# Optimization experiments

Hardware: AMD Instinct MI355X
Metric: run time of the kernel (lower is better)

Reference implementation:

```python
"""Hybrid bidirectional backbone for a diffusion / flow-matching generator over latent tokens.

Each of DEPTH layers (sandwich RMSNorm around every sub-layer, adaLN shift/scale/gate from SiLU(c)):
  1. half-step SwiGLU FFN (macaron, residual weight 1/2)
  2. parallel head-group token mixing: ONE combined input projection whose columns are
     partitioned among three mixers reading the same normalised input:
       - RG-LRU group (Griffin): centred width-4 depthwise conv, block-diagonal gates,
         forward + backward real-gated linear recurrences (separate gate/decay params), GeLU gate
       - GLA group: chunked gated linear attention with low-rank data-dependent key-dim decay,
         forward + backward (separate decay params), per-head RMSNorm, SiLU output gate
       - RWKV-7 group: token shift (2-D quad shift on the latent grid), data-dependent decay,
         generalised delta-rule matrix state, forward + backward (separate decay / in-context-rate
         params), GroupNorm, bonus term, sigmoid-LoRA output gate
     outputs concatenated over head groups -> ONE output projection
  3. half-step SwiGLU FFN (macaron, residual weight 1/2)
Context tokens run through the same weights, modulated by c_ctx, reading only context; each latent
scan (per mixer, per direction) starts from that direction's final context state.

Inputs: x (BATCH, SEQ, D_MODEL), c (BATCH, D_MODEL), ctx (BATCH, CTX_LEN, D_MODEL), c_ctx (D_MODEL,),
        plus per-layer parameters stacked on a leading DEPTH axis.
Output: latent stream (BATCH, SEQ, D_MODEL).
"""
import math, functools
import jax, jax.numpy as jnp
from jax import lax
import numpy as np

D_MODEL = 1024
BATCH = 8
SEQ = 4096
DEPTH = 4

CTX_LEN = 256
GRID_W = 64
D_FF = 2816
N_MOD = 9
NORM_EPS = 1e-6

RG_W = 256
RG_HEADS = 4
RG_BLK = RG_W // RG_HEADS
RG_CONV = 4
RG_C = 8.0

GLA_HEADS = 4
GLA_DK = 48
GLA_DV = 96
GLA_QK = GLA_HEADS * GLA_DK
GLA_W = GLA_HEADS * GLA_DV
GLA_RANK = 16
GLA_TAU = 16.0
GLA_CHUNK = 64

RW_HEADS = 6
RW_N = 64
RW_W = RW_HEADS * RW_N
RW_DECAY_LORA = 64
RW_AAA_LORA = 64
RW_GATE_LORA = 128
RW_GN_EPS = 64e-5

MIX_W = RG_W + GLA_W + RW_W

RG_SIZES = (RG_W, RG_W)
GLA_SIZES = (GLA_QK, GLA_QK, GLA_W, GLA_W, GLA_RANK, GLA_RANK)
RW_SIZES = (RW_W, RW_W, RW_W, RW_DECAY_LORA, RW_DECAY_LORA,
            RW_AAA_LORA, RW_AAA_LORA, RW_GATE_LORA)
RW_P = sum(RW_SIZES)
IN_SIZES = RG_SIZES + GLA_SIZES + (RW_P,)
P_IN = sum(IN_SIZES)


def split_cols(z, sizes):
    return jnp.split(z, [int(s) for s in np.cumsum(sizes)[:-1]], axis=-1)


def rms_norm(x, g, eps=NORM_EPS):
    xf = x.astype(jnp.float32)
    y = xf * lax.rsqrt(jnp.mean(xf * xf, axis=-1, keepdims=True) + eps)
    return (y * g.astype(jnp.float32)).astype(x.dtype)


def modulate(h, shift, scale):
    return h * (1 + scale) + shift


def adaln(cvec, w, b):
    m = jax.nn.silu(cvec) @ w + b
    return m.reshape(cvec.shape[:-1] + (N_MOD, D_MODEL))


def swiglu(h, w1, w3, w2):
    return (jax.nn.silu(h @ w1) * (h @ w3)) @ w2


def ffn_sublayer(h, shift, scale, gate, g_pre, g_post, w1, w3, w2):
    y = swiglu(modulate(rms_norm(h, g_pre), shift, scale), w1, w3, w2)
    return h + 0.5 * gate * rms_norm(y, g_post)


def grid_quad_shift(x, rows):
    B, T, C = x.shape
    g = x.reshape(B, rows, GRID_W, C // 4, 4)
    left = jnp.pad(g[:, :, :-1, :, 0], ((0, 0), (0, 0), (1, 0), (0, 0)))
    right = jnp.pad(g[:, :, 1:, :, 1], ((0, 0), (0, 0), (0, 1), (0, 0)))
    up = jnp.pad(g[:, :-1, :, :, 2], ((0, 0), (1, 0), (0, 0), (0, 0)))
    down = jnp.pad(g[:, 1:, :, :, 3], ((0, 0), (0, 1), (0, 0), (0, 0)))
    return jnp.stack([left, right, up, down], axis=-1).reshape(B, T, C)


def seq_bi_shift(x):
    B, T, C = x.shape
    g = x.reshape(B, T, C // 2, 2)
    prev = jnp.pad(g[:, :-1, :, 0], ((0, 0), (1, 0), (0, 0)))
    nxt = jnp.pad(g[:, 1:, :, 1], ((0, 0), (0, 1), (0, 0)))
    return jnp.stack([prev, nxt], axis=-1).reshape(B, T, C)


def depthwise_conv_centred(x, w, b):
    C = x.shape[-1]
    lo = RG_CONV // 2
    y = lax.conv_general_dilated(x, w[:, None, :].astype(x.dtype), window_strides=(1,),
                                 padding=[(lo, RG_CONV - 1 - lo)],
                                 dimension_numbers=('NWC', 'WIO', 'NWC'),
                                 feature_group_count=C)
    return y + b


def linear_scan(a, b, h0):
    b = b.at[:, 0].add(a[:, 0] * h0)
    def combine(l, r):
        return l[0] * r[0], r[0] * l[1] + r[1]
    _, h = lax.associative_scan(combine, (a, b), axis=1)
    return h


def rglru_direction(xc, ga_w, ga_b, gx_w, gx_b, lam, h0):
    B, T, _ = xc.shape
    xh = xc.reshape(B, T, RG_HEADS, RG_BLK)
    r = jax.nn.sigmoid(jnp.einsum('bthi,hij->bthj', xh, ga_w).reshape(B, T, RG_W) + ga_b)
    i = jax.nn.sigmoid(jnp.einsum('bthi,hij->bthj', xh, gx_w).reshape(B, T, RG_W) + gx_b)
    log_a = -RG_C * r * jax.nn.softplus(-lam)
    a = jnp.exp(log_a)
    mult = jnp.sqrt(-jnp.expm1(2.0 * log_a))
    return linear_scan(a, mult * (i * xc), h0)


def rglru_mixer(xb, gb, conv_w, conv_b, ga_w, ga_b, gx_w, gx_b, lam, h0_f, h0_b):
    xc = depthwise_conv_centred(xb, conv_w, conv_b)
    hf = rglru_direction(xc, ga_w[0], ga_b[0], gx_w[0], gx_b[0], lam[0], h0_f)
    hb = rglru_direction(jnp.flip(xc, 1), ga_w[1], ga_b[1], gx_w[1], gx_b[1], lam[1], h0_b)
    y = (hf + jnp.flip(hb, 1)) * jax.nn.gelu(gb)
    return y, (hf[:, -1], hb[:, -1])


def gla_chunked(q, k, v, log_a, S0):
    B, T, H, _ = q.shape
    DV = v.shape[-1]
    n = T // GLA_CHUNK
    def to_chunks(t):
        return t.reshape(B, n, GLA_CHUNK, H, t.shape[-1]).transpose(1, 0, 3, 2, 4)
    qc, kc, vc, gc = (to_chunks(t) for t in (q, k, v, log_a))
    causal = jnp.tril(jnp.ones((GLA_CHUNK, GLA_CHUNK), dtype=bool))

    def step(S, inp):
        qi, ki, vi, gi = inp
        bcum = jnp.cumsum(gi, axis=2)
        o_inter = jnp.einsum('bhcd,bhde->bhce', qi * jnp.exp(bcum), S)
        diff = bcum[:, :, :, None, :] - bcum[:, :, None, :, :]
        decay = jnp.exp(jnp.where(causal[:, :, None], diff, -jnp.inf))
        A = jnp.einsum('bhid,bhjd,bhijd->bhij', qi, ki, decay)
        o = o_inter + jnp.einsum('bhij,bhje->bhie', A, vi)
        b_last = bcum[:, :, -1:, :]
        S_new = (jnp.exp(b_last[:, :, 0, :])[..., None] * S
                 + jnp.einsum('bhcd,bhce->bhde', ki * jnp.exp(b_last - bcum), vi))
        return S_new, o

    S_fin, o = lax.scan(step, S0, (qc, kc, vc, gc))
    o = o.transpose(1, 0, 3, 2, 4).reshape(B, T, H, DV)
    return o, S_fin


def gla_mixer(q, k, v, og, al_f, al_b, alpha_w2, alpha_b, norm_w, S0_f, S0_b):
    B, T, _ = q.shape
    q = q.reshape(B, T, GLA_HEADS, GLA_DK) * (GLA_DK ** -0.5)
    k = k.reshape(B, T, GLA_HEADS, GLA_DK)
    v = v.reshape(B, T, GLA_HEADS, GLA_DV)
    def log_alpha(lr, w2, b):
        return (jax.nn.log_sigmoid(lr @ w2 + b) / GLA_TAU).reshape(B, T, GLA_HEADS, GLA_DK)
    o_f, S_f = gla_chunked(q, k, v, log_alpha(al_f, alpha_w2[0], alpha_b[0]), S0_f)
    flip = lambda t: jnp.flip(t, 1)
    o_b, S_b = gla_chunked(flip(q), flip(k), flip(v),
                           flip(log_alpha(al_b, alpha_w2[1], alpha_b[1])), S0_b)
    o = rms_norm(o_f + flip(o_b), norm_w)
    y = o.reshape(B, T, GLA_W) * jax.nn.silu(og)
    return y, (S_f, S_b)


def rwkv7_scan(r, w, k, v, a, b, S0):
    def step(S, inp):
        rt, wt, kt, vt, at, bt = inp
        sa = jnp.einsum('bhvk,bhk->bhv', S, at)
        S = S * wt[:, :, None, :] + sa[..., None] * bt[:, :, None, :] + vt[..., None] * kt[:, :, None, :]
        return S, jnp.einsum('bhvk,bhk->bhv', S, rt)
    xs = tuple(jnp.moveaxis(t, 1, 0) for t in (r, w, k, v, a, b))
    S_fin, y = lax.scan(step, S0, xs)
    return jnp.moveaxis(y, 0, 1), S_fin


def rwkv7_mixer(feats, shift_fn, mu, w0, w2, a0, a2, g2, k_k, k_a, r_k, ln_w, ln_b, S0_f, S0_b):
    feats = feats + mu * (shift_fn(feats) - feats)
    r, k, v, wl_f, wl_b, al_f, al_b, gl = split_cols(feats, RW_SIZES)
    B, T, _ = r.shape
    heads = lambda t: t.reshape(B, T, RW_HEADS, RW_N)
    kk = heads(k * k_k)
    kk = kk / jnp.maximum(jnp.linalg.norm(kk, axis=-1, keepdims=True), 1e-12)

    def direction(wl, al, d, S0, reverse):
        log_w = -jax.nn.softplus(-(w0[d] + jnp.tanh(wl) @ w2[d])) - 0.5
        decay = jnp.exp(-jnp.exp(log_w))
        a = jax.nn.sigmoid(a0[d] + al @ a2[d])
        kd = k * (1 + (a - 1) * k_a)
        ins = [heads(r), heads(decay), heads(kd), heads(v), -kk, kk * heads(a)]
        if reverse:
            ins = [jnp.flip(t, 1) for t in ins]
        y, S = rwkv7_scan(*ins, S0)
        if reverse:
            y = jnp.flip(y, 1)
        bonus = jnp.sum(heads(r) * heads(kd) * r_k, axis=-1, keepdims=True) * heads(v)
        return y, bonus, S

    y_f, bonus_f, S_f = direction(wl_f, al_f, 0, S0_f, False)
    y_b, bonus_b, S_b = direction(wl_b, al_b, 1, S0_b, True)
    y = y_f + y_b
    mean = jnp.mean(y, axis=-1, keepdims=True)
    var = jnp.mean(jnp.square(y - mean), axis=-1, keepdims=True)
    y = ((y - mean) * lax.rsqrt(var + RW_GN_EPS)).reshape(B, T, RW_W) * ln_w + ln_b
    y = y + (bonus_f + bonus_b).reshape(B, T, RW_W)
    g = jax.nn.sigmoid(gl) @ g2
    return y * g, (S_f, S_b)


def token_mixer(z, shift_fn, states, mp):
    z = z.astype(jnp.float32)
    xb, gb, q, k, v, og, al_f, al_b, rw = split_cols(z, IN_SIZES)
    y_rg, st_rg = rglru_mixer(xb, gb, mp['rg_conv_w'], mp['rg_conv_b'], mp['rg_gate_a_w'],
                              mp['rg_gate_a_b'], mp['rg_gate_x_w'], mp['rg_gate_x_b'],
                              mp['rg_lambda'], states[0], states[1])
    y_gla, st_gla = gla_mixer(q, k, v, og, al_f, al_b, mp['gla_alpha_w2'], mp['gla_alpha_b'],
                              mp['gla_norm'], states[2], states[3])
    y_rw, st_rw = rwkv7_mixer(rw, shift_fn, mp['rw_mu'], mp['rw_w0'], mp['rw_w2'], mp['rw_a0'],
                              mp['rw_a2'], mp['rw_g2'], mp['rw_k_k'], mp['rw_k_a'], mp['rw_r_k'],
                              mp['rw_ln_w'], mp['rw_ln_b'], states[4], states[5])
    y = jnp.concatenate([y_rg, y_gla, y_rw], axis=-1)
    return y, st_rg + st_gla + st_rw


def setup_inputs(seed: int = 0) -> dict:
    key = jax.random.key(seed)
    ks = iter(jax.random.split(key, 48))
    nrm = lambda shape, s: s * jax.random.normal(next(ks), shape, jnp.float32)
    uni = lambda shape, lo, hi: jax.random.uniform(next(ks), shape, jnp.float32, lo, hi)
    logit = lambda p: jnp.log(p) - jnp.log1p(-p)
    L, D = DEPTH, D_MODEL
    return {
        "x": nrm((BATCH, SEQ, D), 1.0),
        "c": nrm((BATCH, D), 1.0),
        "ctx": nrm((BATCH, CTX_LEN, D), 1.0),
        "c_ctx": nrm((D,), 1.0),
        "w_mod": nrm((L, D, N_MOD * D), 0.5 * D ** -0.5),
        "b_mod": nrm((L, N_MOD * D), 0.02),
        "norm_pre": 1.0 + nrm((L, 3, D), 0.02),
        "norm_post": 1.0 + nrm((L, 3, D), 0.02),
        "ffn_w1": nrm((L, 2, D, D_FF), D ** -0.5),
        "ffn_w3": nrm((L, 2, D, D_FF), D ** -0.5),
        "ffn_w2": nrm((L, 2, D_FF, D), D_FF ** -0.5),
        "w_in": nrm((L, D, P_IN), D ** -0.5),
        "w_out": nrm((L, MIX_W, D), MIX_W ** -0.5),
        "rg_conv_w": nrm((L, RG_CONV, RG_W), RG_CONV ** -0.5),
        "rg_conv_b": nrm((L, RG_W), 0.02),
        "rg_gate_a_w": nrm((L, 2, RG_HEADS, RG_BLK, RG_BLK), RG_BLK ** -0.5),
        "rg_gate_a_b": nrm((L, 2, RG_W), 0.02),
        "rg_gate_x_w": nrm((L, 2, RG_HEADS, RG_BLK, RG_BLK), RG_BLK ** -0.5),
        "rg_gate_x_b": nrm((L, 2, RG_W), 0.02),
        "rg_lambda": logit(uni((L, 2, RG_W), 0.9, 0.999)),
        "gla_alpha_w2": nrm((L, 2, GLA_RANK, GLA_QK), GLA_RANK ** -0.5),
        "gla_alpha_b": nrm((L, 2, GLA_QK), 0.1),
        "gla_norm": 1.0 + nrm((L, GLA_DV), 0.02),
        "rw_mu": uni((L, RW_P), 0.0, 1.0),
        "rw_w0": uni((L, 2, RW_W), -6.0, -1.0),
        "rw_w2": nrm((L, 2, RW_DECAY_LORA, RW_W), 0.5 * RW_DECAY_LORA ** -0.5),
        "rw_a0": nrm((L, 2, RW_W), 0.1),
        "rw_a2": nrm((L, 2, RW_AAA_LORA, RW_W), 0.5 * RW_AAA_LORA ** -0.5),
        "rw_g2": nrm((L, RW_GATE_LORA, RW_W), RW_GATE_LORA ** -0.5),
        "rw_k_k": 0.85 + nrm((L, RW_W), 0.02),
        "rw_k_a": 1.0 + nrm((L, RW_W), 0.02),
        "rw_r_k": nrm((L, RW_HEADS, RW_N), 0.1),
        "rw_ln_w": 1.0 + nrm((L, RW_W), 0.02),
        "rw_ln_b": nrm((L, RW_W), 0.02),
    }


def reference(x, c, ctx, c_ctx, w_mod, b_mod, norm_pre, norm_post, ffn_w1, ffn_w3, ffn_w2,
              w_in, w_out, rg_conv_w, rg_conv_b, rg_gate_a_w, rg_gate_a_b, rg_gate_x_w,
              rg_gate_x_b, rg_lambda, gla_alpha_w2, gla_alpha_b, gla_norm, rw_mu, rw_w0, rw_w2,
              rw_a0, rw_a2, rw_g2, rw_k_k, rw_k_a, rw_r_k, rw_ln_w, rw_ln_b):
    f32 = jnp.float32
    B = x.shape[0]
    rows = x.shape[1] // GRID_W
    lat_shift = functools.partial(grid_quad_shift, rows=rows)
    zero_states = ((jnp.zeros((B, RG_W), f32),) * 2
                   + (jnp.zeros((B, GLA_HEADS, GLA_DK, GLA_DV), f32),) * 2
                   + (jnp.zeros((B, RW_HEADS, RW_N, RW_N), f32),) * 2)
    h, hc = x, ctx
    for l in range(DEPTH):
        last = l == DEPTH - 1
        m_lat = jnp.moveaxis(adaln(c, w_mod[l], b_mod[l]), 1, 0)[:, :, None, :]
        m_ctx = adaln(c_ctx, w_mod[l], b_mod[l])
        mp = {
            'rg_conv_w': rg_conv_w[l], 'rg_conv_b': rg_conv_b[l],
            'rg_gate_a_w': rg_gate_a_w[l], 'rg_gate_a_b': rg_gate_a_b[l],
            'rg_gate_x_w': rg_gate_x_w[l], 'rg_gate_x_b': rg_gate_x_b[l],
            'rg_lambda': rg_lambda[l],
            'gla_alpha_w2': gla_alpha_w2[l], 'gla_alpha_b': gla_alpha_b[l], 'gla_norm': gla_norm[l],
            'rw_mu': rw_mu[l], 'rw_w0': rw_w0[l], 'rw_w2': rw_w2[l], 'rw_a0': rw_a0[l],
            'rw_a2': rw_a2[l], 'rw_g2': rw_g2[l], 'rw_k_k': rw_k_k[l], 'rw_k_a': rw_k_a[l],
            'rw_r_k': rw_r_k[l], 'rw_ln_w': rw_ln_w[l], 'rw_ln_b': rw_ln_b[l],
        }
        h = ffn_sublayer(h, m_lat[0], m_lat[1], m_lat[2], norm_pre[l, 0], norm_post[l, 0],
                         ffn_w1[l, 0], ffn_w3[l, 0], ffn_w2[l, 0])
        hc = ffn_sublayer(hc, m_ctx[0], m_ctx[1], m_ctx[2], norm_pre[l, 0], norm_post[l, 0],
                          ffn_w1[l, 0], ffn_w3[l, 0], ffn_w2[l, 0])
        zc = modulate(rms_norm(hc, norm_pre[l, 1]), m_ctx[3], m_ctx[4]) @ w_in[l]
        yc, ctx_states = token_mixer(zc, seq_bi_shift, zero_states, mp)
        z = modulate(rms_norm(h, norm_pre[l, 1]), m_lat[3], m_lat[4]) @ w_in[l]
        y, _ = token_mixer(z, lat_shift, ctx_states, mp)
        h = h + m_lat[5] * rms_norm(y.astype(h.dtype) @ w_out[l], norm_post[l, 1])
        h = ffn_sublayer(h, m_lat[6], m_lat[7], m_lat[8], norm_pre[l, 2], norm_post[l, 2],
                         ffn_w1[l, 1], ffn_w3[l, 1], ffn_w2[l, 1])
        if not last:
            hc = hc + m_ctx[5] * rms_norm(yc.astype(hc.dtype) @ w_out[l], norm_post[l, 1])
            hc = ffn_sublayer(hc, m_ctx[6], m_ctx[7], m_ctx[8], norm_pre[l, 2], norm_post[l, 2],
                              ffn_w1[l, 1], ffn_w3[l, 1], ffn_w2[l, 1])
    return h
```

## Files before the change

### kernel.hip

```cpp
#include <hip/hip_runtime.h>
#include <hip/hip_cooperative_groups.h>
#include <cstdio>
namespace cg = cooperative_groups;

typedef unsigned short u16;
using bf16x8 = __attribute__((ext_vector_type(8))) short;
using f32x4 = __attribute__((ext_vector_type(4))) float;

#define DEV __device__ __forceinline__

constexpr int NLAT = 32768, NCTXR = 2048, NT = 34816;
constexpr int DM = 1024, DFF = 2816, PIN = 3232, PINP = 3328;
constexpr int Z1W = 1696, Z2W = 1536;
constexpr int NTHREADS = 512;
constexpr size_t SMEM_BYTES = 131072;

constexpr size_t OFF_MOD = 0;
constexpr size_t SZ_MOD = 4ull * 9 * 9216 * 4;
constexpr size_t OFF_HC = OFF_MOD + SZ_MOD;
constexpr size_t SZ_HC = 2048ull * 1024 * 4;
constexpr size_t OFF_INVN = OFF_HC + SZ_HC;
constexpr size_t SZ_INVN = (size_t)NT * 8 * 4;
constexpr size_t OFF_WB = OFF_INVN + SZ_INVN;
constexpr size_t SZ_WB = 5632ull * 1024 * 2 + 1024ull * 2816 * 2;
constexpr size_t OFF_XN = OFF_WB + SZ_WB;
constexpr size_t SZ_XN = (size_t)NT * 1024 * 2;
constexpr size_t OFF_Y = OFF_XN + SZ_XN;
constexpr size_t SZ_Y = SZ_XN;
constexpr size_t OFF_AR = OFF_Y + SZ_Y;
constexpr size_t SZ_384 = (size_t)NT * 384 * 2;
constexpr size_t SZ_256 = (size_t)NT * 256 * 2;
constexpr size_t SZ_192 = (size_t)NT * 192 * 2;
constexpr size_t AR_Z1 = 0;
constexpr size_t AR_Z2 = AR_Z1 + (size_t)NT * Z1W * 2;
constexpr size_t AR_RWP = AR_Z2 + (size_t)NT * Z2W * 2;
constexpr size_t AR_LA = AR_RWP + 7 * SZ_384;
constexpr size_t SZ_AR = AR_LA + 2 * SZ_192;
constexpr size_t WS_TOTAL = OFF_AR + SZ_AR;
constexpr size_t WB_W13T = 0;
constexpr size_t WB_W2T = 5632ull * 1024 * 2;
constexpr size_t WB_WINT = 0;
constexpr size_t WB_WOUTT = WB_WINT + 3328ull * 1024 * 2;
constexpr size_t WB_RWW2T = WB_WOUTT + 1024ull * 1024 * 2;
constexpr size_t WB_RWA2T = WB_RWW2T + 2ull * 384 * 64 * 2;
constexpr size_t WB_RWG2T = WB_RWA2T + 2ull * 384 * 64 * 2;
constexpr size_t WB_RGGT = WB_RWG2T + 384ull * 128 * 2;
constexpr size_t WB_GLAT = WB_RGGT + 16ull * 64 * 64 * 2;

struct Params {
  const float *x, *c, *ctx, *c_ctx, *w_mod, *b_mod, *norm_pre, *norm_post, *ffn_w1, *ffn_w3, *ffn_w2, *w_in, *w_out,
      *rg_conv_w, *rg_conv_b, *rg_gate_a_w, *rg_gate_a_b, *rg_gate_x_w, *rg_gate_x_b, *rg_lambda,
      *gla_alpha_w2, *gla_alpha_b, *gla_norm, *rw_mu, *rw_w0, *rw_w2, *rw_a0, *rw_a2, *rw_g2, *rw_k_k, *rw_k_a,
      *rw_r_k, *rw_ln_w, *rw_ln_b;
  float* out;
  char* ws;
};

extern __shared__ __attribute__((aligned(16))) char g_smem[];

DEV const float* kparg(int off) {
  const char __attribute__((address_space(4)))* kp =
      (const char __attribute__((address_space(4)))*)__builtin_amdgcn_kernarg_segment_ptr();
  return *(const float* volatile const __attribute__((address_space(4)))*)(kp + off);
}
#define KP(name) kparg((int)__builtin_offsetof(Params, name))
#define KWS ((char*)kparg((int)__builtin_offsetof(Params, ws)))
#define KOUT ((float*)kparg((int)__builtin_offsetof(Params, out)))
struct PTag {};

DEV int my_tid() {
  int t = threadIdx.x;
  asm volatile("" : "+v"(t));
  return t;
}
DEV int my_bid() {
  int b = blockIdx.x;
  asm volatile("" : "+s"(b));
  return b;
}
DEV float bf2f(u16 u) { return __uint_as_float(((unsigned)u) << 16); }
DEV u16 f2bf(float f) {
  unsigned u = __float_as_uint(f);
  u += 0x7fffu + ((u >> 16) & 1u);
  return (u16)(u >> 16);
}
DEV unsigned pack2(float a, float b) { return (unsigned)f2bf(a) | ((unsigned)f2bf(b) << 16); }
DEV float lo2f(unsigned u) { return __uint_as_float(u << 16); }
DEV float hi2f(unsigned u) { return __uint_as_float(u & 0xffff0000u); }
DEV float wave_sum(float v) {
#pragma unroll
  for (int o = 32; o > 0; o >>= 1) v += __shfl_xor(v, o, 64);
  return v;
}
DEV float sigmoidf_(float x) { return 1.f / (1.f + __expf(-x)); }
DEV float siluf_(float x) { return x / (1.f + __expf(-x)); }
DEV float log_sigmoidf_(float x) { return fminf(x, 0.f) - log1pf(__expf(-fabsf(x))); }
template <int CTRL>
DEV float dpp_f(float x) {
  return __int_as_float(__builtin_amdgcn_update_dpp(0, __float_as_int(x), CTRL, 0xf, 0xf, true));
}
DEV float quad_sum(float x) {
  x += dpp_f<0xB1>(x);
  x += dpp_f<0x4E>(x);
  return x;
}
DEV float oct_sum(float x) {
  x = quad_sum(x);
  x += dpp_f<0x141>(x);
  return x;
}
DEV int seq_row(int b, int dir, int s) {
  if (s < 256) {
    int t = dir ? 255 - s : s;
    return NLAT + b * 256 + t;
  }
  int t = s - 256;
  t = dir ? 4095 - t : t;
  return b * 4096 + t;
}

DEV void phase_adaln(PTag p) {
  const int ltid = my_tid();
  const int lbid = my_bid();
  (void)ltid; (void)lbid;
  float* sc = (float*)g_smem;
  float* red = sc + 9 * 1024;
  float* mod = (float*)(KWS + OFF_MOD);
  const int tid = ltid;
  for (int i = tid; i < 9 * 1024; i += NTHREADS) {
    int m = i >> 10, k = i & 1023;
    float v = (m < 8) ? KP(c)[m * 1024 + k] : KP(c_ctx)[k];
    sc[i] = siluf_(v);
  }
  __syncthreads();
  for (int job = lbid; job < 256; job += gridDim.x) {
    int l = job >> 6, j0 = (job & 63) * 144;
    const float* W = KP(w_mod) + (size_t)l * 1024 * 9216;
    int cgp = tid % 36, ig = tid / 36;
    if (tid < 504) {
      float acc[9][4];
#pragma unroll
      for (int m = 0; m < 9; ++m)
#pragma unroll
        for (int q = 0; q < 4; ++q) acc[m][q] = 0.f;
#pragma unroll 4
      for (int i = ig; i < 1024; i += 14) {
        float4 w4 = *(const float4*)(W + (size_t)i * 9216 + j0 + cgp * 4);
#pragma unroll
        for (int m = 0; m < 9; ++m) {
          float s = sc[m * 1024 + i];
          acc[m][0] += s * w4.x;
          acc[m][1] += s * w4.y;
          acc[m][2] += s * w4.z;
          acc[m][3] += s * w4.w;
        }
      }
#pragma unroll
      for (int m = 0; m < 9; ++m)
#pragma unroll
        for (int q = 0; q < 4; ++q) red[(ig * 9 + m) * 144 + cgp * 4 + q] = acc[m][q];
    }
    __syncthreads();
    for (int o = tid; o < 9 * 144; o += NTHREADS) {
      int m = o / 144, cc = o % 144;
      float s = KP(b_mod)[l * 9216 + j0 + cc];
#pragma unroll
      for (int g = 0; g < 14; ++g) s += red[(g * 9 + m) * 144 + cc];
      mod[(size_t)(l * 9 + m) * 9216 + j0 + cc] = s;
    }
    __syncthreads();
  }
}

DEV void conv_job(const float* srcA, const float* srcB, int interleave, int ld, int Kvalid, int Nvalid, u16* dst,
                  int Kdst, int Ndst, int& tb) {
  const int ltid = my_tid();
  const int lbid = my_bid();
  (void)ltid; (void)lbid;
  float* tile = (float*)g_smem;
  const int tid = ltid;
  int tk = (Kdst + 63) / 64, nt = (Ndst / 64) * tk;
  int G = gridDim.x;
  int start = (((int)lbid - (tb % G)) % G + G) % G;
  for (int t = start; t < nt; t += G) {
    int nn0 = (t / tk) * 64, k0 = (t % tk) * 64;
    int nl = tid & 63, nn = nn0 + nl;
    const float* src;
    int col;
    bool nv;
    if (interleave) {
      int g = nn >> 5, w = nn & 31;
      col = g * 16 + (w & 15);
      src = (w < 16) ? srcA : srcB;
      nv = true;
    } else {
      col = nn;
      src = srcA;
      nv = nn < Nvalid;
    }
#pragma unroll
    for (int pass = 0; pass < 8; ++pass) {
      int kk = pass * 8 + (tid >> 6);
      int k = k0 + kk;
      float v = (nv && k < Kvalid) ? src[(size_t)k * ld + col] : 0.f;
      tile[nl * 65 + kk] = v;
    }
    __syncthreads();
    {
      int nl2 = tid >> 3, kc = tid & 7;
      int k = k0 + kc * 8;
      if (k < Kdst) {
        const float* tp = tile + nl2 * 65 + kc * 8;
        uint4 o;
        o.x = pack2(tp[0], tp[1]);
        o.y = pack2(tp[2], tp[3]);
        o.z = pack2(tp[4], tp[5]);
        o.w = pack2(tp[6], tp[7]);
        *(uint4*)(dst + (size_t)(nn0 + nl2) * Kdst + k) = o;
      }
    }
    __syncthreads();
  }
  tb += nt;
}

DEV void conv_ffn(PTag p, int l, int f) {
  int tb = 0;
  u16* wb = (u16*)(KWS + OFF_WB);
  size_t o13 = ((size_t)(l * 2 + f)) * 1024 * 2816;
  conv_job(KP(ffn_w1) + o13, KP(ffn_w3) + o13, 1, 2816, 1024, 5632, (u16*)((char*)wb + WB_W13T), 1024, 5632, tb);
  conv_job(KP(ffn_w2) + o13, nullptr, 0, 1024, 2816, 1024, (u16*)((char*)wb + WB_W2T), 2816, 1024, tb);
}
DEV void conv_mixer(PTag p, int l) {
  int tb = 0;
  char* wb = KWS + OFF_WB;
  conv_job(KP(w_in) + (size_t)l * 1024 * PIN, nullptr, 0, PIN, 1024, PIN, (u16*)(wb + WB_WINT), 1024, PINP, tb);
  conv_job(KP(w_out) + (size_t)l * 1024 * 1024, nullptr, 0, 1024, 1024, 1024, (u16*)(wb + WB_WOUTT), 1024, 1024, tb);
  for (int d = 0; d < 2; ++d) {
    conv_job(KP(rw_w2) + (size_t)(l * 2 + d) * 64 * 384, nullptr, 0, 384, 64, 384, (u16*)(wb + WB_RWW2T) + d * 384 * 64, 64,
             384, tb);
    conv_job(KP(rw_a2) + (size_t)(l * 2 + d) * 64 * 384, nullptr, 0, 384, 64, 384, (u16*)(wb + WB_RWA2T) + d * 384 * 64, 64,
             384, tb);
    conv_job(KP(gla_alpha_w2) + (size_t)(l * 2 + d) * 16 * 192, nullptr, 0, 192, 16, 192, (u16*)(wb + WB_GLAT) + d * 192 * 32,
             32, 192, tb);
    for (int h = 0; h < 4; ++h) {
      conv_job(KP(rg_gate_a_w) + (size_t)((l * 2 + d) * 4 + h) * 4096, nullptr, 0, 64, 64, 64,
               (u16*)(wb + WB_RGGT) + ((d * 2 + 0) * 4 + h) * 4096, 64, 64, tb);
      conv_job(KP(rg_gate_x_w) + (size_t)((l * 2 + d) * 4 + h) * 4096, nullptr, 0, 64, 64, 64,
               (u16*)(wb + WB_RGGT) + ((d * 2 + 1) * 4 + h) * 4096, 64, 64, tb);
    }
  }
  conv_job(KP(rw_g2) + (size_t)l * 128 * 384, nullptr, 0, 384, 128, 384, (u16*)(wb + WB_RWG2T), 128, 384, tb);
}

DEV void phase_rows(PTag p, int init, int has_y, const float* gpost, const float* mod_gate, float coef,
                    int has_next, const float* gpre, const float* mod_shift, const float* mod_scale, int Mrows) {
  const int ltid = my_tid();
  const int lbid = my_bid();
  (void)ltid; (void)lbid;
  const int lane = ltid & 63;
  const int gw = lbid * 8 + (ltid >> 6), nw = gridDim.x * 8;
  float* hc = (float*)(KWS + OFF_HC);
  const u16* Y = (const u16*)(KWS + OFF_Y);
  u16* XN = (u16*)(KWS + OFF_XN);
  for (int row = gw; row < Mrows; row += nw) {
    int m = row < NLAT ? (row >> 12) : 8;
    float* hp = row < NLAT ? KOUT + (size_t)row * 1024 : hc + (size_t)(row - NLAT) * 1024;
    float4 h[4];
    if (init) {
      const float* src = row < NLAT ? KP(x) + (size_t)row * 1024 : KP(ctx) + (size_t)(row - NLAT) * 1024;
#pragma unroll
      for (int i = 0; i < 4; ++i) h[i] = ((const float4*)src)[lane + 64 * i];
    } else {
#pragma unroll
      for (int i = 0; i < 4; ++i) h[i] = ((const float4*)hp)[lane + 64 * i];
    }
    if (has_y) {
      float4 y[4];
      float ss = 0.f;
#pragma unroll
      for (int i = 0; i < 4; ++i) {
        uint2 u = ((const uint2*)(Y + (size_t)row * 1024))[lane + 64 * i];
        y[i].x = lo2f(u.x); y[i].y = hi2f(u.x); y[i].z = lo2f(u.y); y[i].w = hi2f(u.y);
        ss += y[i].x * y[i].x + y[i].y * y[i].y + y[i].z * y[i].z + y[i].w * y[i].w;
      }
      ss = wave_sum(ss);
      float rs = rsqrtf(ss * (1.f / 1024.f) + 1e-6f) * coef;
#pragma unroll
      for (int i = 0; i < 4; ++i) {
        float4 g = ((const float4*)(mod_gate + (size_t)m * 9216))[lane + 64 * i];
        float4 gp = ((const float4*)gpost)[lane + 64 * i];
        h[i].x += g.x * (y[i].x * rs * gp.x);
        h[i].y += g.y * (y[i].y * rs * gp.y);
        h[i].z += g.z * (y[i].z * rs * gp.z);
        h[i].w += g.w * (y[i].w * rs * gp.w);
      }
    }
    if (init || has_y) {
#pragma unroll
      for (int i = 0; i < 4; ++i) ((float4*)hp)[lane + 64 * i] = h[i];
    }
    if (has_next) {
      float ss = 0.f;
#pragma unroll
      for (int i = 0; i < 4; ++i) ss += h[i].x * h[i].x + h[i].y * h[i].y + h[i].z * h[i].z + h[i].w * h[i].w;
      ss = wave_sum(ss);
      float rs = rsqrtf(ss * (1.f / 1024.f) + 1e-6f);
#pragma unroll
      for (int i = 0; i < 4; ++i) {
        float4 gp = ((const float4*)gpre)[lane + 64 * i];
        float4 sh = ((const float4*)(mod_shift + (size_t)m * 9216))[lane + 64 * i];
        float4 scl = ((const float4*)(mod_scale + (size_t)m * 9216))[lane + 64 * i];
        float a = (h[i].x * rs * gp.x) * (1.f + scl.x) + sh.x;
        float b = (h[i].y * rs * gp.y) * (1.f + scl.y) + sh.y;
        float c = (h[i].z * rs * gp.z) * (1.f + scl.z) + sh.z;
        float d = (h[i].w * rs * gp.w) * (1.f + scl.w) + sh.w;
        uint2 o;
        o.x = pack2(a, b);
        o.y = pack2(c, d);
        ((uint2*)(XN + (size_t)row * 1024))[lane + 64 * i] = o;
      }
    }
  }
}

constexpr int BM = 256, BK = 64, HALF = 128, HT = HALF * BK;
DEV int lds_byte(int r, int c) {
  int st = (r >> 4) * 2 + (c >> 5), rr = r & 15, cc = c & 31, ob = rr * 64 + cc * 2;
  return st * 1024 + (ob ^ (((ob >> 9) & 1) << 5));
}
DEV void stage_rc(int b, int& R, int& C) {
  int st = b / 1024, sb = b % 1024, swz = sb ^ (((sb >> 9) & 1) << 5);
  R = (st >> 1) * 16 + swz / 64;
  C = (st & 1) * 32 + (swz % 64) / 2;
}
enum { EPI_UP = 0, EPI_Y = 1, EPI_Z = 2 };

template <int K, int EPI>
DEV void gemm_phase(const u16* __restrict__ A, const u16* __restrict__ Bt, int M, int N, u16* __restrict__ O0,
                    u16* __restrict__ O1) {
  const int ltid = my_tid();
  const int lbid = my_bid();
  (void)ltid; (void)lbid;
  u16* shm = (u16*)g_smem;
#define SA(b, h) (shm + ((b) * 2 + (h)) * HT)
#define SB(b, h) (shm + (4 + (b) * 2 + (h)) * HT)
#define STAGE(P, GB, kc)                                                                                        \
  do {                                                                                                           \
    __builtin_amdgcn_global_load_lds((const unsigned*)((const char*)(GB) + vb0 + (kc) * (BK * 2)),              \
                                     (unsigned*)((char*)(P) + wbase), 16, 0, 0);                                 \
    __builtin_amdgcn_global_load_lds((const unsigned*)((const char*)(GB) + vb1 + (kc) * (BK * 2)),              \
                                     (unsigned*)((char*)(P) + wbase + 8192), 16, 0, 0);                          \
  } while (0)
#define LDA(dst, b, h)                                                                                 \
  for (int m = 0; m < 4; ++m)                                                                          \
    for (int k = 0; k < 2; ++k)                                                                        \
  dst[m][k] = *reinterpret_cast<const bf16x8*>(aBase + (((b) * 2 + (h)) * 16384 + m * 2048 + k * 1024))
#define LDB(dst, b, h)                                                                                 \
  for (int n = 0; n < 2; ++n)                                                                          \
    for (int k = 0; k < 2; ++k)                                                                        \
  dst[n][k] = *reinterpret_cast<const bf16x8*>(bBase + (((b) * 2 + (h)) * 16384 + n * 2048 + k * 1024))
#define MMA(ai, bj, At_, Bt_)                                                                          \
  do {                                                                                                 \
    __builtin_amdgcn_s_setprio(1);                                                                     \
    for (int m = 0; m < 4; ++m)                                                                        \
      for (int n = 0; n < 2; ++n)                                                                      \
        for (int k = 0; k < 2; ++k)                                                                    \
          acc[ai][bj][m][n] =                                                                          \
              __builtin_amdgcn_mfma_f32_16x16x32_bf16(At_[m][k], Bt_[n][k], acc[ai][bj][m][n], 0, 0, 0); \
    __builtin_amdgcn_s_setprio(0);                                                                     \
  } while (0)
#define WAIT_V(n) asm volatile("s_waitcnt vmcnt(" #n ")" ::: "memory")
#define WAIT_L(n) asm volatile("s_waitcnt lgkmcnt(" #n ")" ::: "memory")
#define BAR __builtin_amdgcn_s_barrier()
#define SCHED __builtin_amdgcn_sched_barrier(0)

  const int tid = ltid;
  const int tid16 = tid * 16;
  unsigned off0, off1;
  {
    int r, c;
    stage_rc(tid16, r, c);
    off0 = (unsigned)(r * K + c) * 2u;
    stage_rc(tid16 + 8192, r, c);
    off1 = (unsigned)(r * K + c) * 2u;
  }
  const int wbase = __builtin_amdgcn_readfirstlane(tid >> 6) * 1024;
  const int wid = tid >> 6, lane = tid & 63, wr = wid >> 2, wc = wid & 3, fr = lane & 15, fq = lane >> 4;
  const int nM = M / BM, nN = N / BM, nwg = nM * nN;
  constexpr int nt = K / BK;
  const int lo_ = lds_byte(fr, fq * 8);
  const char* aBase = (const char*)g_smem + wr * 8192 + lo_;
  const char* bBase = (const char*)g_smem + 65536 + wc * 4096 + lo_;
  constexpr int WGM = 8;
  for (int tix = lbid; tix < nwg; tix += gridDim.x) {
    int wgid = tix;
    {
      int q = nwg / 8, r = nwg % 8, xcd = wgid % 8, off = wgid / 8;
      wgid = (xcd < r ? xcd * (q + 1) : r * (q + 1) + (xcd - r) * q) + off;
    }
    int nig = WGM * nN, gid = wgid / nig, fm = gid * WGM, gsz = min(nM - fm, WGM);
    int pm = fm + ((wgid % nig) % gsz), pn = (wgid % nig) / gsz, brow = pm * BM, bcol = pn * BM;
    f32x4 acc[2][2][4][2];
#pragma unroll
    for (int a = 0; a < 2; ++a)
#pragma unroll
      for (int b = 0; b < 2; ++b)
#pragma unroll
        for (int m = 0; m < 4; ++m)
#pragma unroll
          for (int n = 0; n < 2; ++n) acc[a][b][m][n] = f32x4{0.f, 0.f, 0.f, 0.f};
    bf16x8 At[4][2], B0[2][2], B1[2][2];
    const u16* gA0 = A + (size_t)brow * K;
    const u16* gA1 = gA0 + (size_t)HALF * K;
    const u16* gB0 = Bt + (size_t)bcol * K;
    const u16* gB1 = gB0 + (size_t)HALF * K;
    unsigned vb0 = off0, vb1 = off1;
    STAGE(SB(0, 0), gB0, 0);
    STAGE(SA(0, 0), gA0, 0);
    STAGE(SB(0, 1), gB1, 0);
    STAGE(SA(0, 1), gA1, 0);
    if (wr == 1) BAR;
    WAIT_V(4);
    BAR;
    STAGE(SB(1, 0), gB0, 1);
    STAGE(SA(1, 0), gA0, 1);
    STAGE(SB(1, 1), gB1, 1);
    WAIT_V(6);
    BAR;
#pragma unroll 1
    for (int t = 0; t < nt - 2; t += 2, vb0 += 2 * BK * 2, vb1 += 2 * BK * 2) {
      LDB(B0, 0, 0); SCHED; LDA(At, 0, 0); STAGE(SA(1, 1), gA1, 1);
      WAIT_L(8); BAR; WAIT_L(0); MMA(0, 0, At, B0); BAR; SCHED;
      LDB(B1, 0, 1); STAGE(SB(0, 0), gB0, 2);
      BAR; WAIT_L(0); MMA(0, 1, At, B1); BAR;
      LDA(At, 0, 1); STAGE(SA(0, 0), gA0, 2);
      BAR; WAIT_L(0); MMA(1, 0, At, B0); BAR; SCHED;
      STAGE(SB(0, 1), gB1, 2);
      WAIT_V(6); BAR; MMA(1, 1, At, B1); BAR;
      LDB(B0, 1, 0); SCHED; LDA(At, 1, 0); STAGE(SA(0, 1), gA1, 2);
      WAIT_L(8); BAR; WAIT_L(0); MMA(0, 0, At, B0); BAR; SCHED;
      LDB(B1, 1, 1); STAGE(SB(1, 0), gB0, 3);
      BAR; WAIT_L(0); MMA(0, 1, At, B1); BAR;
      LDA(At, 1, 1); STAGE(SA(1, 0), gA0, 3);
      BAR; WAIT_L(0); MMA(1, 0, At, B0); BAR; SCHED;
      STAGE(SB(1, 1), gB1, 3);
      WAIT_V(6); BAR; MMA(1, 1, At, B1); BAR;
    }
    {
      LDB(B0, 0, 0); LDA(At, 0, 0); STAGE(SA(1, 1), gA1, 1);
      BAR; WAIT_L(0); MMA(0, 0, At, B0); BAR;
      LDB(B1, 0, 1); BAR; WAIT_L(0); MMA(0, 1, At, B1); BAR;
      LDA(At, 0, 1); WAIT_V(4); BAR; WAIT_L(0); MMA(1, 0, At, B0); MMA(1, 1, At, B1); BAR;
    }
    {
      LDB(B0, 1, 0); LDA(At, 1, 0); WAIT_V(2); BAR; WAIT_L(0); MMA(0, 0, At, B0); BAR;
      LDB(B1, 1, 1); WAIT_V(0); BAR; WAIT_L(0); MMA(0, 1, At, B1); BAR;
      LDA(At, 1, 1); BAR; WAIT_L(0); MMA(1, 0, At, B0); MMA(1, 1, At, B1); BAR;
    }
    if (wr == 0) BAR;
#pragma unroll
    for (int ai = 0; ai < 2; ++ai)
#pragma unroll
      for (int bj = 0; bj < 2; ++bj)
#pragma unroll
        for (int m = 0; m < 4; ++m) {
          int rowb = brow + ai * HALF + wr * 64 + m * 16 + fq * 4;
          if (EPI == EPI_UP) {
            int hcol = ((bcol + bj * HALF + wc * 32) >> 1) + fr;
#pragma unroll
            for (int j = 0; j < 4; ++j) {
              float a = acc[ai][bj][m][0][j], b = acc[ai][bj][m][1][j];
              O0[(size_t)(rowb + j) * DFF + hcol] = f2bf(siluf_(a) * b);
            }
          } else {
#pragma unroll
            for (int n = 0; n < 2; ++n) {
              int col = bcol + bj * HALF + wc * 32 + n * 16 + fr;
#pragma unroll
              for (int j = 0; j < 4; ++j) {
                float v = acc[ai][bj][m][n][j];
                if (EPI == EPI_Y) {
                  O0[(size_t)(rowb + j) * DM + col] = f2bf(v);
                } else {
                  if (col < Z1W) O0[(size_t)(rowb + j) * Z1W + col] = f2bf(v);
                  else if (col < PIN) O1[(size_t)(rowb + j) * Z2W + (col - Z1W)] = f2bf(v);
                }
              }
            }
          }
        }
  }
#undef SA
#undef SB
#undef STAGE
#undef LDA
#undef LDB
#undef MMA
}

DEV bf16x8 ld_frag_g(const u16* p) { return *reinterpret_cast<const bf16x8*>(p); }
DEV bf16x8 ld_frag_s(const u16* p) { return *reinterpret_cast<const bf16x8*>(p); }

constexpr int ALD = 392;
constexpr int XLD = 264;
constexpr int GLD = 40;

DEV void phase_prep(PTag p, int l) {
  const int ltid = my_tid();
  const int lbid = my_bid();
  (void)ltid; (void)lbid;
  const int tid = ltid, lane = tid & 63, wid = tid >> 6;
  const int fr = lane & 15, fq = lane >> 4;
  char* ar = KWS + OFF_AR;
  const u16* Z1 = (const u16*)(ar + AR_Z1);
  const u16* Z2 = (const u16*)(ar + AR_Z2);
  u16* RWP = (u16*)(ar + AR_RWP);
  u16* LA = (u16*)(ar + AR_LA);
  float* invn = (float*)(KWS + OFF_INVN);
  u16* Gout = (u16*)(KWS + OFF_Y);
  u16* RGP = (u16*)(KWS + OFF_XN);
  const char* wb = KWS + OFF_WB;
  u16* A_lds = (u16*)g_smem;
  u16* X_lds = (u16*)(g_smem + 50176);
  u16* Gl_lds = (u16*)(g_smem + 50176 + 33792);
  const float* mu = KP(rw_mu) + (size_t)l * 1536;
  const float* k_k = KP(rw_k_k) + (size_t)l * 384;

  for (int tile = lbid; tile < NT / 64; tile += gridDim.x) {
    const int r0 = tile * 64;
    const bool lat = r0 < NLAT;
    const int tpos0 = lat ? (r0 & 4095) : ((r0 - NLAT) & 255);
    const int seglen = lat ? 4096 : 256;
    for (int it = 0; it < 24; ++it) {
      int q = it * NTHREADS + tid;
      int i = q / 192, cc = q % 192, c0 = cc * 8;
      int row = r0 + i, tpos = tpos0 + i;
      const u16* zr = Z2 + (size_t)row * Z2W + c0;
      uint4 own = *(const uint4*)zr;
      uint4 z4 = {0u, 0u, 0u, 0u};
      uint4 n0 = z4, n1 = z4, n2 = z4, n3 = z4;
      if (lat) {
        int gcol = tpos & 63, grow = tpos >> 6;
        if (gcol > 0) n0 = *(const uint4*)(zr - Z2W);
        if (gcol < 63) n1 = *(const uint4*)(zr + Z2W);
        if (grow > 0) n2 = *(const uint4*)(zr - 64 * Z2W);
        if (grow < 63) n3 = *(const uint4*)(zr + 64 * Z2W);
      } else {
        if (tpos > 0) n0 = *(const uint4*)(zr - Z2W);
        if (tpos < 255) n1 = *(const uint4*)(zr + Z2W);
        n2 = n0;
        n3 = n1;
      }
      float4 mu0 = *(const float4*)(mu + c0), mu1 = *(const float4*)(mu + c0 + 4);
      float f[8];
      {
        float o0 = lo2f(own.x), o1 = hi2f(own.x), o2 = lo2f(own.y), o3 = hi2f(own.y);
        float o4 = lo2f(own.z), o5 = hi2f(own.z), o6 = lo2f(own.w), o7 = hi2f(own.w);
        float s0 = lo2f(n0.x), s1 = hi2f(n1.x), s2 = lo2f(n2.y), s3 = hi2f(n3.y);
        float s4 = lo2f(n0.z), s5 = hi2f(n1.z), s6 = lo2f(n2.w), s7 = hi2f(n3.w);
        f[0] = o0 + mu0.x * (s0 - o0);
        f[1] = o1 + mu0.y * (s1 - o1);
        f[2] = o2 + mu0.z * (s2 - o2);
        f[3] = o3 + mu0.w * (s3 - o3);
        f[4] = o4 + mu1.x * (s4 - o4);
        f[5] = o5 + mu1.y * (s5 - o5);
        f[6] = o6 + mu1.z * (s6 - o6);
        f[7] = o7 + mu1.w * (s7 - o7);
      }
      if (c0 < 1152) {
        int arr = c0 / 384, cin = c0 % 384;
        uint4 o;
        o.x = pack2(f[0], f[1]); o.y = pack2(f[2], f[3]); o.z = pack2(f[4], f[5]); o.w = pack2(f[6], f[7]);
        *(uint4*)(RWP + (size_t)arr * NT * 384 + (size_t)row * 384 + cin) = o;
        if (arr == 1) {
          float4 kk0 = *(const float4*)(k_k + cin), kk1 = *(const float4*)(k_k + cin + 4);
          float a0 = f[0] * kk0.x, a1 = f[1] * kk0.y, a2 = f[2] * kk0.z, a3 = f[3] * kk0.w;
          float a4 = f[4] * kk1.x, a5 = f[5] * kk1.y, a6 = f[6] * kk1.z, a7 = f[7] * kk1.w;
          float ss = a0 * a0 + a1 * a1 + a2 * a2 + a3 * a3 + a4 * a4 + a5 * a5 + a6 * a6 + a7 * a7;
          ss += __shfl_xor(ss, 1, 64);
          ss += __shfl_xor(ss, 2, 64);
          ss += __shfl_xor(ss, 4, 64);
          if ((lane & 7) == 0) invn[(size_t)row * 8 + (cin >> 6)] = 1.f / fmaxf(sqrtf(ss), 1e-12f);
        }
      } else {
        int cl = c0 - 1152;
        if (cl < 128) {
#pragma unroll
          for (int e = 0; e < 8; ++e) f[e] = tanhf(f[e]);
        } else if (cl >= 256) {
#pragma unroll
          for (int e = 0; e < 8; ++e) f[e] = sigmoidf_(f[e]);
        }
        uint4 o;
        o.x = pack2(f[0], f[1]); o.y = pack2(f[2], f[3]); o.z = pack2(f[4], f[5]); o.w = pack2(f[6], f[7]);
        *(uint4*)(A_lds + i * ALD + cl) = o;
      }
    }
    {
      const float* cw = KP(rg_conv_w) + (size_t)l * 4 * 256;
      const float* cb = KP(rg_conv_b) + (size_t)l * 256;
      for (int it = 0; it < 4; ++it) {
        int q = it * NTHREADS + tid;
        int i = q >> 5, c0 = (q & 31) * 8;
        int row = r0 + i, tpos = tpos0 + i;
        float accv[8];
        {
          float4 b0 = *(const float4*)(cb + c0), b1 = *(const float4*)(cb + c0 + 4);
          accv[0] = b0.x; accv[1] = b0.y; accv[2] = b0.z; accv[3] = b0.w;
          accv[4] = b1.x; accv[5] = b1.y; accv[6] = b1.z; accv[7] = b1.w;
        }
#pragma unroll
        for (int j = 0; j < 4; ++j) {
          int tt = tpos + j - 2;
          if (tt >= 0 && tt < seglen) {
            uint4 xv = *(const uint4*)(Z1 + (size_t)(row + j - 2) * Z1W + c0);
            float4 w0 = *(const float4*)(cw + j * 256 + c0), w1 = *(const float4*)(cw + j * 256 + c0 + 4);
            accv[0] += w0.x * lo2f(xv.x); accv[1] += w0.y * hi2f(xv.x);
            accv[2] += w0.z * lo2f(xv.y); accv[3] += w0.w * hi2f(xv.y);
            accv[4] += w1.x * lo2f(xv.z); accv[5] += w1.y * hi2f(xv.z);
            accv[6] += w1.z * lo2f(xv.w); accv[7] += w1.w * hi2f(xv.w);
          }
        }
        uint4 o;
        o.x = pack2(accv[0], accv[1]); o.y = pack2(accv[2], accv[3]);
        o.z = pack2(accv[4], accv[5]); o.w = pack2(accv[6], accv[7]);
        *(uint4*)(X_lds + i * XLD + c0) = o;
      }
      {
        int q = tid;
        int i = q >> 3, d = (q >> 2) & 1, ch = q & 3;
        uint4 o = {0u, 0u, 0u, 0u};
        if (ch < 2) o = *(const uint4*)(Z1 + (size_t)(r0 + i) * Z1W + 1664 + d * 16 + ch * 8);
        *(uint4*)(Gl_lds + (d * 64 + i) * GLD + ch * 8) = o;
      }
    }
    __syncthreads();
    for (int u = wid; u < 120; u += 8) {
      int g = u / 24, ntile = u % 24, n0 = ntile * 16;
      int n = n0 + fr;
      f32x4 acc[4];
#pragma unroll
      for (int m = 0; m < 4; ++m) acc[m] = f32x4{0.f, 0.f, 0.f, 0.f};
      if (g < 4) {
        const u16* Bt = (const u16*)(wb + ((g < 2) ? WB_RWW2T : WB_RWA2T)) + (size_t)(g & 1) * 384 * 64;
        bf16x8 b0 = ld_frag_g(Bt + (size_t)n * 64 + fq * 8), b1 = ld_frag_g(Bt + (size_t)n * 64 + 32 + fq * 8);
#pragma unroll
        for (int m = 0; m < 4; ++m) {
          const u16* ap = A_lds + (m * 16 + fr) * ALD + g * 64 + fq * 8;
          acc[m] = __builtin_amdgcn_mfma_f32_16x16x32_bf16(ld_frag_s(ap), b0, acc[m], 0, 0, 0);
          acc[m] = __builtin_amdgcn_mfma_f32_16x16x32_bf16(ld_frag_s(ap + 32), b1, acc[m], 0, 0, 0);
        }
      } else {
        const u16* Bt = (const u16*)(wb + WB_RWG2T);
        bf16x8 b[4];
#pragma unroll
        for (int k = 0; k < 4; ++k) b[k] = ld_frag_g(Bt + (size_t)n * 128 + k * 32 + fq * 8);
#pragma unroll
        for (int m = 0; m < 4; ++m) {
          const u16* ap = A_lds + (m * 16 + fr) * ALD + 256 + fq * 8;
#pragma unroll
          for (int k = 0; k < 4; ++k)
            acc[m] = __builtin_amdgcn_mfma_f32_16x16x32_bf16(ld_frag_s(ap + k * 32), b[k], acc[m], 0, 0, 0);
        }
      }
      if (g < 2) {
        float w0v = KP(rw_w0)[(size_t)(l * 2 + g) * 384 + n];
        u16* dst = RWP + (size_t)(3 + g) * NT * 384;
#pragma unroll
        for (int m = 0; m < 4; ++m)
#pragma unroll
          for (int j = 0; j < 4; ++j) {
            int row = r0 + m * 16 + fq * 4 + j;
            dst[(size_t)row * 384 + n] = f2bf(sigmoidf_(w0v + acc[m][j]) * 0.60653066f);
          }
      } else if (g < 4) {
        float a0v = KP(rw_a0)[(size_t)(l * 2 + (g - 2)) * 384 + n];
        u16* dst = RWP + (size_t)(5 + (g - 2)) * NT * 384;
#pragma unroll
        for (int m = 0; m < 4; ++m)
#pragma unroll
          for (int j = 0; j < 4; ++j) {
            int row = r0 + m * 16 + fq * 4 + j;
            dst[(size_t)row * 384 + n] = f2bf(sigmoidf_(a0v + acc[m][j]));
          }
      } else {
#pragma unroll
        for (int m = 0; m < 4; ++m)
#pragma unroll
          for (int j = 0; j < 4; ++j) {
            int row = r0 + m * 16 + fq * 4 + j;
            Gout[(size_t)row * 384 + n] = f2bf(acc[m][j]);
          }
      }
    }
    for (int u = wid; u < 32; u += 8) {
      int d = u >> 4, hd = (u >> 2) & 3, ntile = u & 3;
      int nl = ntile * 16 + fr;
      int ch = hd * 64 + nl;
      const u16* Ba = (const u16*)(wb + WB_RGGT) + (size_t)((d * 2 + 0) * 4 + hd) * 4096 + nl * 64;
      const u16* Bx = (const u16*)(wb + WB_RGGT) + (size_t)((d * 2 + 1) * 4 + hd) * 4096 + nl * 64;
      bf16x8 ba0 = ld_frag_g(Ba + fq * 8), ba1 = ld_frag_g(Ba + 32 + fq * 8);
      bf16x8 bx0 = ld_frag_g(Bx + fq * 8), bx1 = ld_frag_g(Bx + 32 + fq * 8);
      float gab = KP(rg_gate_a_b)[(size_t)(l * 2 + d) * 256 + ch];
      float gxb = KP(rg_gate_x_b)[(size_t)(l * 2 + d) * 256 + ch];
      float lam = KP(rg_lambda)[(size_t)(l * 2 + d) * 256 + ch];
      float spl = log1pf(__expf(-lam)) * 8.f;
      u16* dla = RGP + (size_t)(d * 2 + 0) * NT * 256;
      u16* dbx = RGP + (size_t)(d * 2 + 1) * NT * 256;
#pragma unroll
      for (int m = 0; m < 4; ++m) {
        const u16* ap = X_lds + (m * 16 + fr) * XLD + hd * 64 + fq * 8;
        bf16x8 a0 = ld_frag_s(ap), a1 = ld_frag_s(ap + 32);
        f32x4 ca = f32x4{0.f, 0.f, 0.f, 0.f}, cx = ca;
        ca = __builtin_amdgcn_mfma_f32_16x16x32_bf16(a0, ba0, ca, 0, 0, 0);
        ca = __builtin_amdgcn_mfma_f32_16x16x32_bf16(a1, ba1, ca, 0, 0, 0);
        cx = __builtin_amdgcn_mfma_f32_16x16x32_bf16(a0, bx0, cx, 0, 0, 0);
        cx = __builtin_amdgcn_mfma_f32_16x16x32_bf16(a1, bx1, cx, 0, 0, 0);
#pragma unroll
        for (int j = 0; j < 4; ++j) {
          int il = m * 16 + fq * 4 + j;
          int row = r0 + il;
          float r = sigmoidf_(ca[j] + gab), ig = sigmoidf_(cx[j] + gxb);
          float loga = -r * spl;
          float mult = sqrtf(fmaxf(-expm1f(2.f * loga), 0.f));
          float xc = bf2f(X_lds[il * XLD + ch]);
          dla[(size_t)row * 256 + ch] = f2bf(loga);
          dbx[(size_t)row * 256 + ch] = f2bf(mult * ig * xc);
        }
      }
    }
    for (int u = wid; u < 24; u += 8) {
      int d = u / 12, ntile = u % 12;
      int n = ntile * 16 + fr;
      const u16* Bt = (const u16*)(wb + WB_GLAT) + (size_t)d * 192 * 32;
      bf16x8 b0 = ld_frag_g(Bt + (size_t)n * 32 + fq * 8);
      float bb = KP(gla_alpha_b)[(size_t)(l * 2 + d) * 192 + n];
      u16* dst = LA + (size_t)d * NT * 192;
#pragma unroll
      for (int m = 0; m < 4; ++m) {
        const u16* ap = Gl_lds + (d * 64 + m * 16 + fr) * GLD + fq * 8;
        f32x4 cacc = f32x4{0.f, 0.f, 0.f, 0.f};
        cacc = __builtin_amdgcn_mfma_f32_16x16x32_bf16(ld_frag_s(ap), b0, cacc, 0, 0, 0);
#pragma unroll
        for (int j = 0; j < 4; ++j) {
          int row = r0 + m * 16 + fq * 4 + j;
          dst[(size_t)row * 192 + n] = f2bf(log_sigmoidf_(cacc[j] + bb) * (1.f / 16.f));
        }
      }
    }
    __syncthreads();
  }
}

constexpr int TC = 32;
constexpr int NSTEP = 4352;

DEV void scan_rwkv(PTag p, int l, int task) {
  const int ltid = my_tid();
  const int lbid = my_bid();
  (void)ltid; (void)lbid;
  const int tid = ltid, lane = tid & 63, w = tid >> 6;
  const int b = task / 12, h = (task % 12) >> 1, dir = task & 1;
  char* ar = KWS + OFF_AR;
  const u16* RWP = (const u16*)(ar + AR_RWP);
  const u16* Rg = RWP, *Kg = RWP + (size_t)NT * 384, *Vg = RWP + (size_t)2 * NT * 384;
  const u16* Ug = RWP + (size_t)(3 + dir) * NT * 384, *Ag = RWP + (size_t)(5 + dir) * NT * 384;
  const float* invn = (const float*)(KWS + OFF_INVN);
  u16* Yd = (u16*)(ar + AR_Z2) + (size_t)dir * NT * 384;
  float* buf = (float*)g_smem;
  float* ybuf = buf + 2 * TC * 384;
  const int rl = lane >> 3, kg = lane & 7;
  const int lstep = tid >> 4, lq = tid & 15;
  const int ce = h * 64 + lq * 4;
  float4 kkc = *(const float4*)(KP(rw_k_k) + (size_t)l * 384 + ce);
  float4 kac = *(const float4*)(KP(rw_k_a) + (size_t)l * 384 + ce);
  float S[8];
#pragma unroll
  for (int j = 0; j < 8; ++j) S[j] = 0.f;

  uint2 gr, gk, gv, gu, ga;
  float gin;
  auto issue = [&](int c) {
    int row = seq_row(b, dir, c * TC + lstep);
    size_t o = (size_t)row * 384 + ce;
    gr = *(const uint2*)(Rg + o);
    gk = *(const uint2*)(Kg + o);
    gv = *(const uint2*)(Vg + o);
    gu = *(const uint2*)(Ug + o);
    ga = *(const uint2*)(Ag + o);
    gin = invn[(size_t)row * 8 + h];
  };
  auto commit = [&](int c) {
    float* d = buf + (size_t)((c & 1) * TC + lstep) * 384 + lq * 4;
    float r0 = lo2f(gr.x), r1 = hi2f(gr.x), r2 = lo2f(gr.y), r3 = hi2f(gr.y);
    float k0 = lo2f(gk.x), k1 = hi2f(gk.x), k2 = lo2f(gk.y), k3 = hi2f(gk.y);
    float v0 = lo2f(gv.x), v1 = hi2f(gv.x), v2 = lo2f(gv.y), v3 = hi2f(gv.y);
    float u0 = lo2f(gu.x), u1 = hi2f(gu.x), u2 = lo2f(gu.y), u3 = hi2f(gu.y);
    float a0 = lo2f(ga.x), a1 = hi2f(ga.x), a2 = lo2f(ga.y), a3 = hi2f(ga.y);
    *(float4*)(d + 0) = make_float4(__expf(-u0), __expf(-u1), __expf(-u2), __expf(-u3));
    *(float4*)(d + 64) = make_float4(k0 * (1.f + (a0 - 1.f) * kac.x), k1 * (1.f + (a1 - 1.f) * kac.y),
                                     k2 * (1.f + (a2 - 1.f) * kac.z), k3 * (1.f + (a3 - 1.f) * kac.w));
    float q0 = k0 * kkc.x * gin, q1 = k1 * kkc.y * gin, q2 = k2 * kkc.z * gin, q3 = k3 * kkc.w * gin;
    *(float4*)(d + 128) = make_float4(-q0, -q1, -q2, -q3);
    *(float4*)(d + 192) = make_float4(q0 * a0, q1 * a1, q2 * a2, q3 * a3);
    *(float4*)(d + 256) = make_float4(r0, r1, r2, r3);
    *(float4*)(d + 320) = make_float4(v0, v1, v2, v3);
  };
  issue(0);
  commit(0);
  __syncthreads();
  constexpr int NCH = NSTEP / TC;
#pragma unroll 1
  for (int c = 0; c < NCH; ++c) {
    if (c + 1 < NCH) issue(c + 1);
    const float* cb = buf + (size_t)(c & 1) * TC * 384;
    float* yb = ybuf + (c & 1) * TC * 64;
#pragma unroll 4
    for (int s = 0; s < TC; ++s) {
      const float* sb = cb + s * 384 + kg * 8;
      float4 w0 = *(const float4*)(sb), w1 = *(const float4*)(sb + 4);
      float4 k0 = *(const float4*)(sb + 64), k1 = *(const float4*)(sb + 68);
      float4 a0 = *(const float4*)(sb + 128), a1 = *(const float4*)(sb + 132);
      float4 b0 = *(const float4*)(sb + 192), b1 = *(const float4*)(sb + 196);
      float4 r0 = *(const float4*)(sb + 256), r1 = *(const float4*)(sb + 260);
      float vv = cb[s * 384 + 320 + w * 8 + rl];
      float sa = S[0] * a0.x;
      sa = fmaf(S[1], a0.y, sa); sa = fmaf(S[2], a0.z, sa); sa = fmaf(S[3], a0.w, sa);
      sa = fmaf(S[4], a1.x, sa); sa = fmaf(S[5], a1.y, sa); sa = fmaf(S[6], a1.z, sa); sa = fmaf(S[7], a1.w, sa);
      sa = oct_sum(sa);
      S[0] = fmaf(S[0], w0.x, fmaf(sa, b0.x, vv * k0.x));
      S[1] = fmaf(S[1], w0.y, fmaf(sa, b0.y, vv * k0.y));
      S[2] = fmaf(S[2], w0.z, fmaf(sa, b0.z, vv * k0.z));
      S[3] = fmaf(S[3], w0.w, fmaf(sa, b0.w, vv * k0.w));
      S[4] = fmaf(S[4], w1.x, fmaf(sa, b1.x, vv * k1.x));
      S[5] = fmaf(S[5], w1.y, fmaf(sa, b1.y, vv * k1.y));
      S[6] = fmaf(S[6], w1.z, fmaf(sa, b1.z, vv * k1.z));
      S[7] = fmaf(S[7], w1.w, fmaf(sa, b1.w, vv * k1.w));
      float y = S[0] * r0.x;
      y = fmaf(S[1], r0.y, y); y = fmaf(S[2], r0.z, y); y = fmaf(S[3], r0.w, y);
      y = fmaf(S[4], r1.x, y); y = fmaf(S[5], r1.y, y); y = fmaf(S[6], r1.z, y); y = fmaf(S[7], r1.w, y);
      y = oct_sum(y);
      if (kg == 0) yb[s * 64 + w * 8 + rl] = y;
    }
    if (c + 1 < NCH) commit(c + 1);
    __syncthreads();
    {
      int row = seq_row(b, dir, c * TC + lstep);
      float4 yv = *(const float4*)(yb + lstep * 64 + lq * 4);
      uint2 o;
      o.x = pack2(yv.x, yv.y);
      o.y = pack2(yv.z, yv.w);
      *(uint2*)(Yd + (size_t)row * 384 + ce) = o;
    }
  }
  __syncthreads();
}

DEV void scan_gla(PTag p, int l, int task) {
  const int ltid = my_tid();
  const int lbid = my_bid();
  (void)ltid; (void)lbid;
  const int tid = ltid, lane = tid & 63, w = tid >> 6;
  const int b = task >> 3, hd = (task >> 1) & 3, dir = task & 1;
  char* ar = KWS + OFF_AR;
  const u16* Z1 = (const u16*)(ar + AR_Z1);
  const u16* LAg = (const u16*)(ar + AR_LA) + (size_t)dir * NT * 192;
  u16* Od = (u16*)(ar + AR_Z2) + (size_t)(2 + dir) * NT * 384;
  float* buf = (float*)g_smem;
  float* obuf = buf + 2 * TC * 240;
  const int el = lane >> 2, dg = lane & 3;
  const int e = w * 16 + el;
  const int lstep = tid >> 4, lq = tid & 15;
  float S[12];
#pragma unroll
  for (int j = 0; j < 12; ++j) S[j] = 0.f;
  uint2 gq, gk, gl_, gv0, gv1;
  auto issue = [&](int c) {
    int row = seq_row(b, dir, c * TC + lstep);
    const u16* zr = Z1 + (size_t)row * Z1W;
    uint2 z = {0u, 0u};
    gq = z; gk = z; gl_ = z; gv1 = z;
    if (lq < 12) {
      gq = *(const uint2*)(zr + 512 + hd * 48 + lq * 4);
      gk = *(const uint2*)(zr + 704 + hd * 48 + lq * 4);
      gl_ = *(const uint2*)(LAg + (size_t)row * 192 + hd * 48 + lq * 4);
    }
    gv0 = *(const uint2*)(zr + 896 + hd * 96 + lq * 4);
    if (lq < 8) gv1 = *(const uint2*)(zr + 896 + hd * 96 + 64 + lq * 4);
  };
  auto commit = [&](int c) {
    float* d = buf + (size_t)((c & 1) * TC + lstep) * 240;
    const float qs = 0.14433756729740643f;
    if (lq < 12) {
      *(float4*)(d + lq * 4) = make_float4(__expf(lo2f(gl_.x)), __expf(hi2f(gl_.x)), __expf(lo2f(gl_.y)), __expf(hi2f(gl_.y)));
      *(float4*)(d + 48 + lq * 4) = make_float4(lo2f(gk.x), hi2f(gk.x), lo2f(gk.y), hi2f(gk.y));
      *(float4*)(d + 96 + lq * 4) = make_float4(lo2f(gq.x) * qs, hi2f(gq.x) * qs, lo2f(gq.y) * qs, hi2f(gq.y) * qs);
    }
    *(float4*)(d + 144 + lq * 4) = make_float4(lo2f(gv0.x), hi2f(gv0.x), lo2f(gv0.y), hi2f(gv0.y));
    if (lq < 8) *(float4*)(d + 144 + 64 + lq * 4) = make_float4(lo2f(gv1.x), hi2f(gv1.x), lo2f(gv1.y), hi2f(gv1.y));
  };
  issue(0);
  commit(0);
  __syncthreads();
  constexpr int NCH = NSTEP / TC;
#pragma unroll 1
  for (int c = 0; c < NCH; ++c) {
    if (c + 1 < NCH) issue(c + 1);
    const float* cb = buf + (size_t)(c & 1) * TC * 240;
    float* ob = obuf + (c & 1) * TC * 96;
    if (w < 6) {
#pragma unroll 4
      for (int s = 0; s < TC; ++s) {
        const float* sb = cb + s * 240 + dg * 12;
        float4 a0 = *(const float4*)(sb), a1 = *(const float4*)(sb + 4), a2 = *(const float4*)(sb + 8);
        float4 k0 = *(const float4*)(sb + 48), k1 = *(const float4*)(sb + 52), k2 = *(const float4*)(sb + 56);
        float4 q0 = *(const float4*)(sb + 96), q1 = *(const float4*)(sb + 100), q2 = *(const float4*)(sb + 104);
        float vv = cb[s * 240 + 144 + e];
        S[0] = fmaf(a0.x, S[0], k0.x * vv); S[1] = fmaf(a0.y, S[1], k0.y * vv);
        S[2] = fmaf(a0.z, S[2], k0.z * vv); S[3] = fmaf(a0.w, S[3], k0.w * vv);
        S[4] = fmaf(a1.x, S[4], k1.x * vv); S[5] = fmaf(a1.y, S[5], k1.y * vv);
        S[6] = fmaf(a1.z, S[6], k1.z * vv); S[7] = fmaf(a1.w, S[7], k1.w * vv);
        S[8] = fmaf(a2.x, S[8], k2.x * vv); S[9] = fmaf(a2.y, S[9], k2.y * vv);
        S[10] = fmaf(a2.z, S[10], k2.z * vv); S[11] = fmaf(a2.w, S[11], k2.w * vv);
        float o = q0.x * S[0];
        o = fmaf(q0.y, S[1], o); o = fmaf(q0.z, S[2], o); o = fmaf(q0.w, S[3], o);
        o = fmaf(q1.x, S[4], o); o = fmaf(q1.y, S[5], o); o = fmaf(q1.z, S[6], o); o = fmaf(q1.w, S[7], o);
        o = fmaf(q2.x, S[8], o); o = fmaf(q2.y, S[9], o); o = fmaf(q2.z, S[10], o); o = fmaf(q2.w, S[11], o);
        o = quad_sum(o);
        if (dg == 0) ob[s * 96 + e] = o;
      }
    }
    if (c + 1 < NCH) commit(c + 1);
    __syncthreads();
    {
      int row = seq_row(b, dir, c * TC + lstep);
      u16* orow = Od + (size_t)row * 384 + hd * 96;
      float4 v0 = *(const float4*)(ob + lstep * 96 + lq * 4);
      uint2 o;
      o.x = pack2(v0.x, v0.y); o.y = pack2(v0.z, v0.w);
      *(uint2*)(orow + lq * 4) = o;
      if (lq < 8) {
        float4 v1 = *(const float4*)(ob + lstep * 96 + 64 + lq * 4);
        o.x = pack2(v1.x, v1.y); o.y = pack2(v1.z, v1.w);
        *(uint2*)(orow + 64 + lq * 4) = o;
      }
    }
  }
  __syncthreads();
}

DEV void scan_rg(PTag p, int task) {
  const int ltid = my_tid();
  const int lbid = my_bid();
  (void)ltid; (void)lbid;
  const int tid = ltid;
  const int b = task >> 3, dir = (task >> 2) & 1, cq = task & 3;
  const u16* RGP = (const u16*)(KWS + OFF_XN);
  const u16* LAg = RGP + (size_t)(dir * 2 + 0) * NT * 256;
  const u16* BXg = RGP + (size_t)(dir * 2 + 1) * NT * 256;
  u16* Hd = (u16*)(KWS + OFF_Y) + (size_t)NT * 384 + (size_t)dir * NT * 256;
  float* sA = (float*)g_smem;
  float* sB = sA + 512;
  const int tcn = tid >> 6, lc = tid & 63, ch = cq * 64 + lc;
  const int s0 = tcn * 544;
  float A = 1.f, B = 0.f;
#pragma unroll 8
  for (int s = 0; s < 544; ++s) {
    int row = seq_row(b, dir, s0 + s);
    float la = bf2f(LAg[(size_t)row * 256 + ch]);
    float bx = bf2f(BXg[(size_t)row * 256 + ch]);
    float a = __expf(la);
    B = fmaf(a, B, bx);
    A *= a;
  }
  sA[tid] = A;
  sB[tid] = B;
  __syncthreads();
  float hst = 0.f;
  for (int c2 = 0; c2 < tcn; ++c2) hst = fmaf(sA[c2 * 64 + lc], hst, sB[c2 * 64 + lc]);
#pragma unroll 8
  for (int s = 0; s < 544; ++s) {
    int row = seq_row(b, dir, s0 + s);
    float la = bf2f(LAg[(size_t)row * 256 + ch]);
    float bx = bf2f(BXg[(size_t)row * 256 + ch]);
    float a = __expf(la);
    hst = fmaf(a, hst, bx);
    Hd[(size_t)row * 256 + ch] = f2bf(hst);
  }
  __syncthreads();
}

DEV void phase_scan(PTag p, int l) {
  const int ltid = my_tid();
  const int lbid = my_bid();
  (void)ltid; (void)lbid;
  for (int task = lbid; task < 224; task += gridDim.x) {
    if (task < 96) scan_rwkv(p, l, task);
    else if (task < 160) scan_gla(p, l, task - 96);
    else scan_rg(p, task - 160);
  }
}

DEV float gelu_tanh(float x) {
  float u = 0.7978845608028654f * (x + 0.044715f * x * x * x);
  return 0.5f * x * (1.f + tanhf(u));
}
DEV void phase_post(PTag p, int l) {
  const int ltid = my_tid();
  const int lbid = my_bid();
  (void)ltid; (void)lbid;
  const int lane = ltid & 63;
  const int gw = lbid * 8 + (ltid >> 6), nw = gridDim.x * 8;
  char* ar = KWS + OFF_AR;
  const u16* Z1 = (const u16*)(ar + AR_Z1);
  const u16* RWP = (const u16*)(ar + AR_RWP);
  const u16* RWY = (const u16*)(ar + AR_Z2);
  const u16* Gg = (const u16*)(KWS + OFF_Y);
  const u16* RGH = Gg + (size_t)NT * 384;
  u16* YM = (u16*)(KWS + OFF_XN);
  const float* gnorm = KP(gla_norm) + (size_t)l * 96;
  const float* r_k = KP(rw_r_k) + (size_t)l * 384;
  const float* k_a = KP(rw_k_a) + (size_t)l * 384;
  const float* ln_w = KP(rw_ln_w) + (size_t)l * 384;
  const float* ln_b = KP(rw_ln_b) + (size_t)l * 384;
  for (int row = gw; row < NT; row += nw) {
    {
      uint2 hf = *(const uint2*)(RGH + (size_t)row * 256 + lane * 4);
      uint2 hb = *(const uint2*)(RGH + (size_t)NT * 256 + (size_t)row * 256 + lane * 4);
      uint2 gb = *(const uint2*)(Z1 + (size_t)row * Z1W + 256 + lane * 4);
      float y0 = (lo2f(hf.x) + lo2f(hb.x)) * gelu_tanh(lo2f(gb.x));
      float y1 = (hi2f(hf.x) + hi2f(hb.x)) * gelu_tanh(hi2f(gb.x));
      float y2 = (lo2f(hf.y) + lo2f(hb.y)) * gelu_tanh(lo2f(gb.y));
      float y3 = (hi2f(hf.y) + hi2f(hb.y)) * gelu_tanh(hi2f(gb.y));
      uint2 o;
      o.x = pack2(y0, y1); o.y = pack2(y2, y3);
      *(uint2*)(YM + (size_t)row * 1024 + lane * 4) = o;
    }
    {
      const u16* of = RWY + (size_t)2 * NT * 384 + (size_t)row * 384;
      const u16* ob = RWY + (size_t)3 * NT * 384 + (size_t)row * 384;
      const u16* og = Z1 + (size_t)row * Z1W + 1280;
#pragma unroll
      for (int hd = 0; hd < 4; ++hd) {
        float v0 = bf2f(of[hd * 96 + lane]) + bf2f(ob[hd * 96 + lane]);
        float v1 = 0.f;
        if (lane < 32) v1 = bf2f(of[hd * 96 + 64 + lane]) + bf2f(ob[hd * 96 + 64 + lane]);
        float ss = wave_sum(v0 * v0 + v1 * v1);
        float rs = rsqrtf(ss * (1.f / 96.f) + 1e-6f);
        float g0 = bf2f(og[hd * 96 + lane]);
        YM[(size_t)row * 1024 + 256 + hd * 96 + lane] = f2bf(v0 * rs * gnorm[lane] * siluf_(g0));
        if (lane < 32) {
          float g1 = bf2f(og[hd * 96 + 64 + lane]);
          YM[(size_t)row * 1024 + 256 + hd * 96 + 64 + lane] = f2bf(v1 * rs * gnorm[64 + lane] * siluf_(g1));
        }
      }
    }
    {
      size_t ro = (size_t)row * 384;
#pragma unroll
      for (int j = 0; j < 6; ++j) {
        int idx = j * 64 + lane;
        float y = bf2f(RWY[ro + idx]) + bf2f(RWY[(size_t)NT * 384 + ro + idx]);
        float mean = wave_sum(y) * (1.f / 64.f);
        float dlt = y - mean;
        float var = wave_sum(dlt * dlt) * (1.f / 64.f);
        float yn = dlt * rsqrtf(var + 64e-5f) * ln_w[idx] + ln_b[idx];
        float r = bf2f(RWP[ro + idx]);
        float k = bf2f(RWP[(size_t)NT * 384 + ro + idx]);
        float v = bf2f(RWP[(size_t)2 * NT * 384 + ro + idx]);
        float af = bf2f(RWP[(size_t)5 * NT * 384 + ro + idx]);
        float ab = bf2f(RWP[(size_t)6 * NT * 384 + ro + idx]);
        float bon = wave_sum(r * k * r_k[idx] * (2.f + (af + ab - 2.f) * k_a[idx]));
        yn += bon * v;
        float g = bf2f(Gg[ro + idx]);
        YM[(size_t)row * 1024 + 640 + idx] = f2bf(yn * g);
      }
    }
  }
}

constexpr int NPHASES = 2 + 12 * 4;

DEV void run_phase(PTag p, int ph) {
  float* mod = (float*)(KWS + OFF_MOD);
  char* ws = KWS;
  u16* XN = (u16*)(ws + OFF_XN);
  u16* Yb = (u16*)(ws + OFF_Y);
  u16* U = (u16*)(ws + OFF_AR);
  if (ph == 0) {
    phase_adaln(p);
    __syncthreads();
    conv_ffn(p, 0, 0);
    return;
  }
  if (ph == 1) {
    phase_rows(p, 1, 0, nullptr, nullptr, 0.f, 1, KP(norm_pre) + 0, mod + 0 * 1024, mod + 1 * 1024, NT);
    return;
  }
  int q = ph - 2, l = q / 12, k = q % 12;
  const float* modl = mod + (size_t)l * 9 * 9216;
  const bool last = (l == 3);
  const int Mlate = last ? NLAT : NT;
  switch (k) {
    case 0:
      gemm_phase<1024, EPI_UP>(XN, (const u16*)(ws + OFF_WB + WB_W13T), NT, 5632, U, nullptr);
      break;
    case 1:
      gemm_phase<2816, EPI_Y>(U, (const u16*)(ws + OFF_WB + WB_W2T), NT, 1024, Yb, nullptr);
      break;
    case 2:
      phase_rows(p, 0, 1, KP(norm_post) + (size_t)(l * 3 + 0) * 1024, modl + 2 * 1024, 0.5f, 1,
                 KP(norm_pre) + (size_t)(l * 3 + 1) * 1024, modl + 3 * 1024, modl + 4 * 1024, NT);
      conv_mixer(p, l);
      break;
    case 3:
      gemm_phase<1024, EPI_Z>(XN, (const u16*)(ws + OFF_WB + WB_WINT), NT, PINP, (u16*)(ws + OFF_AR + AR_Z1),
                              (u16*)(ws + OFF_AR + AR_Z2));
      break;
    case 4:
      phase_prep(p, l);
      break;
    case 5:
      phase_scan(p, l);
      break;
    case 6:
      phase_post(p, l);
      break;
    case 7:
      gemm_phase<1024, EPI_Y>(XN, (const u16*)(ws + OFF_WB + WB_WOUTT), Mlate, 1024, Yb, nullptr);
      break;
    case 8:
      phase_rows(p, 0, 1, KP(norm_post) + (size_t)(l * 3 + 1) * 1024, modl + 5 * 1024, 1.0f, 1,
                 KP(norm_pre) + (size_t)(l * 3 + 2) * 1024, modl + 6 * 1024, modl + 7 * 1024, Mlate);
      conv_ffn(p, l, 1);
      break;
    case 9:
      gemm_phase<1024, EPI_UP>(XN, (const u16*)(ws + OFF_WB + WB_W13T), Mlate, 5632, U, nullptr);
      break;
    case 10:
      gemm_phase<2816, EPI_Y>(U, (const u16*)(ws + OFF_WB + WB_W2T), Mlate, 1024, Yb, nullptr);
      break;
    case 11:
      if (!last) {
        const float* modn = mod + (size_t)(l + 1) * 9 * 9216;
        phase_rows(p, 0, 1, KP(norm_post) + (size_t)(l * 3 + 2) * 1024, modl + 8 * 1024, 0.5f, 1,
                   KP(norm_pre) + (size_t)((l + 1) * 3 + 0) * 1024, modn + 0 * 1024, modn + 1 * 1024, NT);
        conv_ffn(p, l + 1, 0);
      } else {
        phase_rows(p, 0, 1, KP(norm_post) + (size_t)(l * 3 + 2) * 1024, modl + 8 * 1024, 0.5f, 0, nullptr, nullptr,
                   nullptr, NLAT);
      }
      break;
  }
}

__global__ void __launch_bounds__(NTHREADS, 2) mega_kernel(Params params_, int ph_lo, int ph_hi) {
  PTag p;
  cg::grid_group grid = cg::this_grid();
  for (int ph = ph_lo; ph < ph_hi; ++ph) {
    if (ph > ph_lo) grid.sync();
    run_phase(p, ph);
  }
}

extern "C" void kernel_launch(void* const* d_in, const int* in_sizes, int n_in, void* d_out, int out_size, void* d_ws,
                              size_t ws_size, hipStream_t stream) {
  static int grid_blocks = 0;
  if (!grid_blocks) {
    int dev = 0, cus = 0, per_cu = 0;
    hipGetDevice(&dev);
    hipDeviceGetAttribute(&cus, hipDeviceAttributeMultiprocessorCount, dev);
    hipFuncSetAttribute((const void*)mega_kernel, hipFuncAttributeMaxDynamicSharedMemorySize, (int)SMEM_BYTES);
    hipOccupancyMaxActiveBlocksPerMultiprocessor(&per_cu, mega_kernel, NTHREADS, SMEM_BYTES);
    if (per_cu < 1) per_cu = 1;
    grid_blocks = cus * per_cu;
    if (ws_size < WS_TOTAL) fprintf(stderr, "workspace too small: %zu < %zu\n", ws_size, (size_t)WS_TOTAL);
  }
  Params p{};
  const float** pp = (const float**)&p;
  for (int i = 0; i < 34; ++i) pp[i] = (const float*)d_in[i];
  p.out = (float*)d_out;
  p.ws = (char*)d_ws;
#ifdef MULTI_LAUNCH
  for (int ph = 0; ph < NPHASES; ++ph) {
    hipLaunchKernelGGL(mega_kernel, dim3(grid_blocks), dim3(NTHREADS), SMEM_BYTES, stream, p, ph, ph + 1);
  }
#else
  int lo = 0, hi = NPHASES;
  void* args[] = {&p, &lo, &hi};
  hipError_t e = hipLaunchCooperativeKernel((const void*)mega_kernel, dim3(grid_blocks), dim3(NTHREADS), args,
                                            SMEM_BYTES, stream);
  if (e != hipSuccess) fprintf(stderr, "cooperative launch failed: %s (grid %d)\n", hipGetErrorString(e), grid_blocks);
#endif
}
```

Before: 16.20 ms.

## Split RWKV scan by state halves, fuse RG-LRU scan into GLA, vectorize epilogues

Each RWKV scan task now covers half the value rows, which doubles the task count and uses packed two-wide FMAs with 16-lane reductions. The RG-LRU recurrence is folded into the GLA scan task, run by a spare wave and fed through the same double-buffered staging path. The prep-phase MFMA operands are swapped so each lane owns four consecutive columns, allowing vectorized bias loads and packed stores. Transcendentals move to fast rcp/exp/log approximations, which costs some accuracy. Compile-time phase-repeat macros are also added for profiling and default to one repetition.

```diff
diff --git a/kernel.hip b/kernel.hip
--- a/kernel.hip
+++ b/kernel.hip
@@ -92,9 +92,10 @@
   for (int o = 32; o > 0; o >>= 1) v += __shfl_xor(v, o, 64);
   return v;
 }
-DEV float sigmoidf_(float x) { return 1.f / (1.f + __expf(-x)); }
-DEV float siluf_(float x) { return x / (1.f + __expf(-x)); }
-DEV float log_sigmoidf_(float x) { return fminf(x, 0.f) - log1pf(__expf(-fabsf(x))); }
+DEV float sigmoidf_(float x) { return __builtin_amdgcn_rcpf(1.f + __expf(-x)); }
+DEV float siluf_(float x) { return x * __builtin_amdgcn_rcpf(1.f + __expf(-x)); }
+DEV float tanhf_(float x) { return 1.f - 2.f * __builtin_amdgcn_rcpf(1.f + __expf(2.f * x)); }
+DEV float log_sigmoidf_(float x) { return fminf(x, 0.f) - __logf(1.f + __expf(-fabsf(x))); }
 template <int CTRL>
 DEV float dpp_f(float x) {
   return __int_as_float(__builtin_amdgcn_update_dpp(0, __float_as_int(x), CTRL, 0xf, 0xf, true));
@@ -587,7 +588,7 @@
         int cl = c0 - 1152;
         if (cl < 128) {
 #pragma unroll
-          for (int e = 0; e < 8; ++e) f[e] = tanhf(f[e]);
+          for (int e = 0; e < 8; ++e) f[e] = tanhf_(f[e]);
         } else if (cl >= 256) {
 #pragma unroll
           for (int e = 0; e < 8; ++e) f[e] = sigmoidf_(f[e]);
@@ -639,6 +640,7 @@
     for (int u = wid; u < 120; u += 8) {
       int g = u / 24, ntile = u % 24, n0 = ntile * 16;
       int n = n0 + fr;
+      int nc = n0 + fq * 4;
       f32x4 acc[4];
 #pragma unroll
       for (int m = 0; m < 4; ++m) acc[m] = f32x4{0.f, 0.f, 0.f, 0.f};
@@ -648,8 +650,8 @@
 #pragma unroll
         for (int m = 0; m < 4; ++m) {
           const u16* ap = A_lds + (m * 16 + fr) * ALD + g * 64 + fq * 8;
-          acc[m] = __builtin_amdgcn_mfma_f32_16x16x32_bf16(ld_frag_s(ap), b0, acc[m], 0, 0, 0);
-          acc[m] = __builtin_amdgcn_mfma_f32_16x16x32_bf16(ld_frag_s(ap + 32), b1, acc[m], 0, 0, 0);
+          acc[m] = __builtin_amdgcn_mfma_f32_16x16x32_bf16(b0, ld_frag_s(ap), acc[m], 0, 0, 0);
+          acc[m] = __builtin_amdgcn_mfma_f32_16x16x32_bf16(b1, ld_frag_s(ap + 32), acc[m], 0, 0, 0);
         }
       } else {
         const u16* Bt = (const u16*)(wb + WB_RWG2T);
@@ -661,51 +663,56 @@
           const u16* ap = A_lds + (m * 16 + fr) * ALD + 256 + fq * 8;
 #pragma unroll
           for (int k = 0; k < 4; ++k)
-            acc[m] = __builtin_amdgcn_mfma_f32_16x16x32_bf16(ld_frag_s(ap + k * 32), b[k], acc[m], 0, 0, 0);
+            acc[m] = __builtin_amdgcn_mfma_f32_16x16x32_bf16(b[k], ld_frag_s(ap + k * 32), acc[m], 0, 0, 0);
         }
       }
       if (g < 2) {
-        float w0v = KP(rw_w0)[(size_t)(l * 2 + g) * 384 + n];
+        float4 w0v = *(const float4*)(KP(rw_w0) + (size_t)(l * 2 + g) * 384 + nc);
         u16* dst = RWP + (size_t)(3 + g) * NT * 384;
 #pragma unroll
-        for (int m = 0; m < 4; ++m)
-#pragma unroll
-          for (int j = 0; j < 4; ++j) {
-            int row = r0 + m * 16 + fq * 4 + j;
-            dst[(size_t)row * 384 + n] = f2bf(sigmoidf_(w0v + acc[m][j]) * 0.60653066f);
-          }
+        for (int m = 0; m < 4; ++m) {
+          int row = r0 + m * 16 + fr;
+          uint2 o;
+          o.x = pack2(sigmoidf_(w0v.x + acc[m][0]) * 0.60653066f, sigmoidf_(w0v.y + acc[m][1]) * 0.60653066f);
+          o.y = pack2(sigmoidf_(w0v.z + acc[m][2]) * 0.60653066f, sigmoidf_(w0v.w + acc[m][3]) * 0.60653066f);
+          *(uint2*)(dst + (size_t)row * 384 + nc) = o;
+        }
       } else if (g < 4) {
-        float a0v = KP(rw_a0)[(size_t)(l * 2 + (g - 2)) * 384 + n];
+        float4 a0v = *(const float4*)(KP(rw_a0) + (size_t)(l * 2 + (g - 2)) * 384 + nc);
         u16* dst = RWP + (size_t)(5 + (g - 2)) * NT * 384;
 #pragma unroll
-        for (int m = 0; m < 4; ++m)
-#pragma unroll
-          for (int j = 0; j < 4; ++j) {
-            int row = r0 + m * 16 + fq * 4 + j;
-            dst[(size_t)row * 384 + n] = f2bf(sigmoidf_(a0v + acc[m][j]));
-          }
+        for (int m = 0; m < 4; ++m) {
+          int row = r0 + m * 16 + fr;
+          uint2 o;
+          o.x = pack2(sigmoidf_(a0v.x + acc[m][0]), sigmoidf_(a0v.y + acc[m][1]));
+          o.y = pack2(sigmoidf_(a0v.z + acc[m][2]), sigmoidf_(a0v.w + acc[m][3]));
+          *(uint2*)(dst + (size_t)row * 384 + nc) = o;
+        }
       } else {
 #pragma unroll
-        for (int m = 0; m < 4; ++m)
-#pragma unroll
-          for (int j = 0; j < 4; ++j) {
-            int row = r0 + m * 16 + fq * 4 + j;
-            Gout[(size_t)row * 384 + n] = f2bf(acc[m][j]);
-          }
+        for (int m = 0; m < 4; ++m) {
+          int row = r0 + m * 16 + fr;
+          uint2 o;
+          o.x = pack2(acc[m][0], acc[m][1]);
+          o.y = pack2(acc[m][2], acc[m][3]);
+          *(uint2*)(Gout + (size_t)row * 384 + nc) = o;
+        }
       }
     }
     for (int u = wid; u < 32; u += 8) {
       int d = u >> 4, hd = (u >> 2) & 3, ntile = u & 3;
       int nl = ntile * 16 + fr;
-      int ch = hd * 64 + nl;
+      int chc = hd * 64 + ntile * 16 + fq * 4;
       const u16* Ba = (const u16*)(wb + WB_RGGT) + (size_t)((d * 2 + 0) * 4 + hd) * 4096 + nl * 64;
       const u16* Bx = (const u16*)(wb + WB_RGGT) + (size_t)((d * 2 + 1) * 4 + hd) * 4096 + nl * 64;
       bf16x8 ba0 = ld_frag_g(Ba + fq * 8), ba1 = ld_frag_g(Ba + 32 + fq * 8);
       bf16x8 bx0 = ld_frag_g(Bx + fq * 8), bx1 = ld_frag_g(Bx + 32 + fq * 8);
-      float gab = KP(rg_gate_a_b)[(size_t)(l * 2 + d) * 256 + ch];
-      float gxb = KP(rg_gate_x_b)[(size_t)(l * 2 + d) * 256 + ch];
-      float lam = KP(rg_lambda)[(size_t)(l * 2 + d) * 256 + ch];
-      float spl = log1pf(__expf(-lam)) * 8.f;
+      float4 gab = *(const float4*)(KP(rg_gate_a_b) + (size_t)(l * 2 + d) * 256 + chc);
+      float4 gxb = *(const float4*)(KP(rg_gate_x_b) + (size_t)(l * 2 + d) * 256 + chc);
+      float4 lam = *(const float4*)(KP(rg_lambda) + (size_t)(l * 2 + d) * 256 + chc);
+      float spl[4] = {__logf(1.f + __expf(-lam.x)) * 8.f, __logf(1.f + __expf(-lam.y)) * 8.f,
+                      __logf(1.f + __expf(-lam.z)) * 8.f, __logf(1.f + __expf(-lam.w)) * 8.f};
+      float gabv[4] = {gab.x, gab.y, gab.z, gab.w}, gxbv[4] = {gxb.x, gxb.y, gxb.z, gxb.w};
       u16* dla = RGP + (size_t)(d * 2 + 0) * NT * 256;
       u16* dbx = RGP + (size_t)(d * 2 + 1) * NT * 256;
 #pragma unroll
@@ -713,40 +720,48 @@
         const u16* ap = X_lds + (m * 16 + fr) * XLD + hd * 64 + fq * 8;
         bf16x8 a0 = ld_frag_s(ap), a1 = ld_frag_s(ap + 32);
         f32x4 ca = f32x4{0.f, 0.f, 0.f, 0.f}, cx = ca;
-        ca = __builtin_amdgcn_mfma_f32_16x16x32_bf16(a0, ba0, ca, 0, 0, 0);
-        ca = __builtin_amdgcn_mfma_f32_16x16x32_bf16(a1, ba1, ca, 0, 0, 0);
-        cx = __builtin_amdgcn_mfma_f32_16x16x32_bf16(a0, bx0, cx, 0, 0, 0);
-        cx = __builtin_amdgcn_mfma_f32_16x16x32_bf16(a1, bx1, cx, 0, 0, 0);
+        ca = __builtin_amdgcn_mfma_f32_16x16x32_bf16(ba0, a0, ca, 0, 0, 0);
+        ca = __builtin_amdgcn_mfma_f32_16x16x32_bf16(ba1, a1, ca, 0, 0, 0);
+        cx = __builtin_amdgcn_mfma_f32_16x16x32_bf16(bx0, a0, cx, 0, 0, 0);
+        cx = __builtin_amdgcn_mfma_f32_16x16x32_bf16(bx1, a1, cx, 0, 0, 0);
+        int il = m * 16 + fr;
+        int row = r0 + il;
+        uint2 xcv = *(const uint2*)(X_lds + il * XLD + chc);
+        float xc[4] = {lo2f(xcv.x), hi2f(xcv.x), lo2f(xcv.y), hi2f(xcv.y)};
+        float la[4], bx[4];
 #pragma unroll
         for (int j = 0; j < 4; ++j) {
-          int il = m * 16 + fq * 4 + j;
-          int row = r0 + il;
-          float r = sigmoidf_(ca[j] + gab), ig = sigmoidf_(cx[j] + gxb);
-          float loga = -r * spl;
-          float mult = sqrtf(fmaxf(-expm1f(2.f * loga), 0.f));
-          float xc = bf2f(X_lds[il * XLD + ch]);
-          dla[(size_t)row * 256 + ch] = f2bf(loga);
-          dbx[(size_t)row * 256 + ch] = f2bf(mult * ig * xc);
-        }
+          float r = sigmoidf_(ca[j] + gabv[j]), ig = sigmoidf_(cx[j] + gxbv[j]);
+          float loga = -r * spl[j];
+          float mult = __builtin_amdgcn_sqrtf(fmaxf(1.f - __expf(2.f * loga), 0.f));
+          la[j] = loga;
+          bx[j] = mult * ig * xc[j];
+        }
+        uint2 o;
+        o.x = pack2(la[0], la[1]); o.y = pack2(la[2], la[3]);
+        *(uint2*)(dla + (size_t)row * 256 + chc) = o;
+        o.x = pack2(bx[0], bx[1]); o.y = pack2(bx[2], bx[3]);
+        *(uint2*)(dbx + (size_t)row * 256 + chc) = o;
       }
     }
     for (int u = wid; u < 24; u += 8) {
       int d = u / 12, ntile = u % 12;
       int n = ntile * 16 + fr;
+      int nc = ntile * 16 + fq * 4;
       const u16* Bt = (const u16*)(wb + WB_GLAT) + (size_t)d * 192 * 32;
       bf16x8 b0 = ld_frag_g(Bt + (size_t)n * 32 + fq * 8);
-      float bb = KP(gla_alpha_b)[(size_t)(l * 2 + d) * 192 + n];
+      float4 bb = *(const float4*)(KP(gla_alpha_b) + (size_t)(l * 2 + d) * 192 + nc);
       u16* dst = LA + (size_t)d * NT * 192;
 #pragma unroll
       for (int m = 0; m < 4; ++m) {
         const u16* ap = Gl_lds + (d * 64 + m * 16 + fr) * GLD + fq * 8;
         f32x4 cacc = f32x4{0.f, 0.f, 0.f, 0.f};
-        cacc = __builtin_amdgcn_mfma_f32_16x16x32_bf16(ld_frag_s(ap), b0, cacc, 0, 0, 0);
-#pragma unroll
-        for (int j = 0; j < 4; ++j) {
-          int row = r0 + m * 16 + fq * 4 + j;
-          dst[(size_t)row * 192 + n] = f2bf(log_sigmoidf_(cacc[j] + bb) * (1.f / 16.f));
-        }
+        cacc = __builtin_amdgcn_mfma_f32_16x16x32_bf16(b0, ld_frag_s(ap), cacc, 0, 0, 0);
+        int row = r0 + m * 16 + fr;
+        uint2 o;
+        o.x = pack2(log_sigmoidf_(cacc[0] + bb.x) * (1.f / 16.f), log_sigmoidf_(cacc[1] + bb.y) * (1.f / 16.f));
+        o.y = pack2(log_sigmoidf_(cacc[2] + bb.z) * (1.f / 16.f), log_sigmoidf_(cacc[3] + bb.w) * (1.f / 16.f));
+        *(uint2*)(dst + (size_t)row * 192 + nc) = o;
       }
     }
     __syncthreads();
@@ -755,13 +770,20 @@
 
 constexpr int TC = 32;
 constexpr int NSTEP = 4352;
+typedef float v2f __attribute__((ext_vector_type(2)));
+DEV v2f pkfma(v2f a, v2f b, v2f c) { return __builtin_elementwise_fma(a, b, c); }
+DEV float hex_sum(float x) {
+  x = quad_sum(x);
+  x += dpp_f<0x141>(x);
+  x += dpp_f<0x140>(x);
+  return x;
+}
 
 DEV void scan_rwkv(PTag p, int l, int task) {
   const int ltid = my_tid();
-  const int lbid = my_bid();
-  (void)ltid; (void)lbid;
   const int tid = ltid, lane = tid & 63, w = tid >> 6;
-  const int b = task / 12, h = (task % 12) >> 1, dir = task & 1;
+  const int half = task & 1, sc = task >> 1;
+  const int b = sc / 12, h = (sc % 12) >> 1, dir = sc & 1;
   char* ar = KWS + OFF_AR;
   const u16* RWP = (const u16*)(ar + AR_RWP);
   const u16* Rg = RWP, *Kg = RWP + (size_t)NT * 384, *Vg = RWP + (size_t)2 * NT * 384;
@@ -770,14 +792,13 @@
   u16* Yd = (u16*)(ar + AR_Z2) + (size_t)dir * NT * 384;
   float* buf = (float*)g_smem;
   float* ybuf = buf + 2 * TC * 384;
-  const int rl = lane >> 3, kg = lane & 7;
+  const int rl = lane >> 4, kg = lane & 15;
+  const int lrow = w * 4 + rl;
   const int lstep = tid >> 4, lq = tid & 15;
   const int ce = h * 64 + lq * 4;
   float4 kkc = *(const float4*)(KP(rw_k_k) + (size_t)l * 384 + ce);
   float4 kac = *(const float4*)(KP(rw_k_a) + (size_t)l * 384 + ce);
-  float S[8];
-#pragma unroll
-  for (int j = 0; j < 8; ++j) S[j] = 0.f;
+  v2f S0 = {0.f, 0.f}, S1 = {0.f, 0.f};
 
   uint2 gr, gk, gv, gu, ga;
   float gin;
@@ -815,67 +836,65 @@
   for (int c = 0; c < NCH; ++c) {
     if (c + 1 < NCH) issue(c + 1);
     const float* cb = buf + (size_t)(c & 1) * TC * 384;
-    float* yb = ybuf + (c & 1) * TC * 64;
+    float* yb = ybuf + (c & 1) * TC * 32;
 #pragma unroll 4
     for (int s = 0; s < TC; ++s) {
-      const float* sb = cb + s * 384 + kg * 8;
-      float4 w0 = *(const float4*)(sb), w1 = *(const float4*)(sb + 4);
-      float4 k0 = *(const float4*)(sb + 64), k1 = *(const float4*)(sb + 68);
-      float4 a0 = *(const float4*)(sb + 128), a1 = *(const float4*)(sb + 132);
-      float4 b0 = *(const float4*)(sb + 192), b1 = *(const float4*)(sb + 196);
-      float4 r0 = *(const float4*)(sb + 256), r1 = *(const float4*)(sb + 260);
-      float vv = cb[s * 384 + 320 + w * 8 + rl];
-      float sa = S[0] * a0.x;
-      sa = fmaf(S[1], a0.y, sa); sa = fmaf(S[2], a0.z, sa); sa = fmaf(S[3], a0.w, sa);
-      sa = fmaf(S[4], a1.x, sa); sa = fmaf(S[5], a1.y, sa); sa = fmaf(S[6], a1.z, sa); sa = fmaf(S[7], a1.w, sa);
-      sa = oct_sum(sa);
-      S[0] = fmaf(S[0], w0.x, fmaf(sa, b0.x, vv * k0.x));
-      S[1] = fmaf(S[1], w0.y, fmaf(sa, b0.y, vv * k0.y));
-      S[2] = fmaf(S[2], w0.z, fmaf(sa, b0.z, vv * k0.z));
-      S[3] = fmaf(S[3], w0.w, fmaf(sa, b0.w, vv * k0.w));
-      S[4] = fmaf(S[4], w1.x, fmaf(sa, b1.x, vv * k1.x));
-      S[5] = fmaf(S[5], w1.y, fmaf(sa, b1.y, vv * k1.y));
-      S[6] = fmaf(S[6], w1.z, fmaf(sa, b1.z, vv * k1.z));
-      S[7] = fmaf(S[7], w1.w, fmaf(sa, b1.w, vv * k1.w));
-      float y = S[0] * r0.x;
-      y = fmaf(S[1], r0.y, y); y = fmaf(S[2], r0.z, y); y = fmaf(S[3], r0.w, y);
-      y = fmaf(S[4], r1.x, y); y = fmaf(S[5], r1.y, y); y = fmaf(S[6], r1.z, y); y = fmaf(S[7], r1.w, y);
-      y = oct_sum(y);
-      if (kg == 0) yb[s * 64 + w * 8 + rl] = y;
+      const float* sb = cb + s * 384 + kg * 4;
+      float4 w4 = *(const float4*)(sb), k4 = *(const float4*)(sb + 64), a4 = *(const float4*)(sb + 128);
+      float4 b4 = *(const float4*)(sb + 192), r4 = *(const float4*)(sb + 256);
+      float vv = cb[s * 384 + 320 + half * 32 + lrow];
+      v2f t = S0 * v2f{a4.x, a4.y};
+      t = pkfma(S1, v2f{a4.z, a4.w}, t);
+      float sa = hex_sum(t.x + t.y);
+      v2f sa2 = {sa, sa}, vv2 = {vv, vv};
+      S0 = pkfma(S0, v2f{w4.x, w4.y}, pkfma(sa2, v2f{b4.x, b4.y}, vv2 * v2f{k4.x, k4.y}));
+      S1 = pkfma(S1, v2f{w4.z, w4.w}, pkfma(sa2, v2f{b4.z, b4.w}, vv2 * v2f{k4.z, k4.w}));
+      v2f y2 = S0 * v2f{r4.x, r4.y};
+      y2 = pkfma(S1, v2f{r4.z, r4.w}, y2);
+      float y = hex_sum(y2.x + y2.y);
+      if (kg == 0) yb[s * 32 + lrow] = y;
     }
     if (c + 1 < NCH) commit(c + 1);
     __syncthreads();
-    {
+    if (lq < 8) {
       int row = seq_row(b, dir, c * TC + lstep);
-      float4 yv = *(const float4*)(yb + lstep * 64 + lq * 4);
+      float4 yv = *(const float4*)(yb + lstep * 32 + lq * 4);
       uint2 o;
       o.x = pack2(yv.x, yv.y);
       o.y = pack2(yv.z, yv.w);
-      *(uint2*)(Yd + (size_t)row * 384 + ce) = o;
+      *(uint2*)(Yd + (size_t)row * 384 + h * 64 + half * 32 + lq * 4) = o;
     }
   }
   __syncthreads();
 }
 
-DEV void scan_gla(PTag p, int l, int task) {
+DEV void scan_gla_rg(PTag p, int l, int task) {
   const int ltid = my_tid();
-  const int lbid = my_bid();
-  (void)ltid; (void)lbid;
   const int tid = ltid, lane = tid & 63, w = tid >> 6;
   const int b = task >> 3, hd = (task >> 1) & 3, dir = task & 1;
   char* ar = KWS + OFF_AR;
   const u16* Z1 = (const u16*)(ar + AR_Z1);
   const u16* LAg = (const u16*)(ar + AR_LA) + (size_t)dir * NT * 192;
   u16* Od = (u16*)(ar + AR_Z2) + (size_t)(2 + dir) * NT * 384;
+  const u16* RGP = (const u16*)(KWS + OFF_XN);
+  const u16* RLA = RGP + (size_t)(dir * 2 + 0) * NT * 256;
+  const u16* RBX = RGP + (size_t)(dir * 2 + 1) * NT * 256;
+  u16* Hd = (u16*)(KWS + OFF_Y) + (size_t)NT * 384 + (size_t)dir * NT * 256;
+  constexpr int GST = 288;
   float* buf = (float*)g_smem;
-  float* obuf = buf + 2 * TC * 240;
-  const int el = lane >> 2, dg = lane & 3;
-  const int e = w * 16 + el;
+  float* obuf = buf + 2 * TC * GST;
+  unsigned* rgbuf = (unsigned*)(obuf + 2 * TC * 96);
+  u16* hbuf = (u16*)(rgbuf + 2 * TC * 64);
+  const int el = lane >> 3, dg = lane & 7;
+  const int c0 = w * 16 + el, c1 = c0 + 8;
   const int lstep = tid >> 4, lq = tid & 15;
-  float S[12];
-#pragma unroll
-  for (int j = 0; j < 12; ++j) S[j] = 0.f;
-  uint2 gq, gk, gl_, gv0, gv1;
+  v2f S[2][3];
+#pragma unroll
+  for (int c = 0; c < 2; ++c)
+#pragma unroll
+    for (int j = 0; j < 3; ++j) S[c][j] = v2f{0.f, 0.f};
+  float hst = 0.f;
+  uint2 gq, gk, gl_, gv0, gv1, rla, rbx;
   auto issue = [&](int c) {
     int row = seq_row(b, dir, c * TC + lstep);
     const u16* zr = Z1 + (size_t)row * Z1W;
@@ -888,17 +907,34 @@
     }
     gv0 = *(const uint2*)(zr + 896 + hd * 96 + lq * 4);
     if (lq < 8) gv1 = *(const uint2*)(zr + 896 + hd * 96 + 64 + lq * 4);
+    rla = *(const uint2*)(RLA + (size_t)row * 256 + hd * 64 + lq * 4);
+    rbx = *(const uint2*)(RBX + (size_t)row * 256 + hd * 64 + lq * 4);
   };
   auto commit = [&](int c) {
-    float* d = buf + (size_t)((c & 1) * TC + lstep) * 240;
+    float* d = buf + (size_t)((c & 1) * TC + lstep) * GST;
     const float qs = 0.14433756729740643f;
     if (lq < 12) {
-      *(float4*)(d + lq * 4) = make_float4(__expf(lo2f(gl_.x)), __expf(hi2f(gl_.x)), __expf(lo2f(gl_.y)), __expf(hi2f(gl_.y)));
-      *(float4*)(d + 48 + lq * 4) = make_float4(lo2f(gk.x), hi2f(gk.x), lo2f(gk.y), hi2f(gk.y));
-      *(float4*)(d + 96 + lq * 4) = make_float4(lo2f(gq.x) * qs, hi2f(gq.x) * qs, lo2f(gq.y) * qs, hi2f(gq.y) * qs);
-    }
-    *(float4*)(d + 144 + lq * 4) = make_float4(lo2f(gv0.x), hi2f(gv0.x), lo2f(gv0.y), hi2f(gv0.y));
-    if (lq < 8) *(float4*)(d + 144 + 64 + lq * 4) = make_float4(lo2f(gv1.x), hi2f(gv1.x), lo2f(gv1.y), hi2f(gv1.y));
+      float av[4] = {__expf(lo2f(gl_.x)), __expf(hi2f(gl_.x)), __expf(lo2f(gl_.y)), __expf(hi2f(gl_.y))};
+      float kv[4] = {lo2f(gk.x), hi2f(gk.x), lo2f(gk.y), hi2f(gk.y)};
+      float qv[4] = {lo2f(gq.x) * qs, hi2f(gq.x) * qs, lo2f(gq.y) * qs, hi2f(gq.y) * qs};
+#pragma unroll
+      for (int e = 0; e < 4; ++e) {
+        int dd = lq * 4 + e;
+        int pos = (dd / 6) * 8 + (dd % 6);
+        d[pos] = av[e];
+        d[64 + pos] = kv[e];
+        d[128 + pos] = qv[e];
+      }
+    }
+    *(float4*)(d + 192 + lq * 4) = make_float4(lo2f(gv0.x), hi2f(gv0.x), lo2f(gv0.y), hi2f(gv0.y));
+    if (lq < 8) *(float4*)(d + 192 + 64 + lq * 4) = make_float4(lo2f(gv1.x), hi2f(gv1.x), lo2f(gv1.y), hi2f(gv1.y));
+    unsigned* rd = rgbuf + (size_t)((c & 1) * TC + lstep) * 64 + lq * 4;
+    uint4 ro;
+    ro.x = (rla.x & 0xffffu) | (rbx.x << 16);
+    ro.y = (rla.x >> 16) | (rbx.x & 0xffff0000u);
+    ro.z = (rla.y & 0xffffu) | (rbx.y << 16);
+    ro.w = (rla.y >> 16) | (rbx.y & 0xffff0000u);
+    *(uint4*)rd = ro;
   };
   issue(0);
   commit(0);
@@ -907,28 +943,46 @@
 #pragma unroll 1
   for (int c = 0; c < NCH; ++c) {
     if (c + 1 < NCH) issue(c + 1);
-    const float* cb = buf + (size_t)(c & 1) * TC * 240;
+    const float* cb = buf + (size_t)(c & 1) * TC * GST;
     float* ob = obuf + (c & 1) * TC * 96;
     if (w < 6) {
 #pragma unroll 4
       for (int s = 0; s < TC; ++s) {
-        const float* sb = cb + s * 240 + dg * 12;
-        float4 a0 = *(const float4*)(sb), a1 = *(const float4*)(sb + 4), a2 = *(const float4*)(sb + 8);
-        float4 k0 = *(const float4*)(sb + 48), k1 = *(const float4*)(sb + 52), k2 = *(const float4*)(sb + 56);
-        float4 q0 = *(const float4*)(sb + 96), q1 = *(const float4*)(sb + 100), q2 = *(const float4*)(sb + 104);
-        float vv = cb[s * 240 + 144 + e];
-        S[0] = fmaf(a0.x, S[0], k0.x * vv); S[1] = fmaf(a0.y, S[1], k0.y * vv);
-        S[2] = fmaf(a0.z, S[2], k0.z * vv); S[3] = fmaf(a0.w, S[3], k0.w * vv);
-        S[4] = fmaf(a1.x, S[4], k1.x * vv); S[5] = fmaf(a1.y, S[5], k1.y * vv);
-        S[6] = fmaf(a1.z, S[6], k1.z * vv); S[7] = fmaf(a1.w, S[7], k1.w * vv);
-        S[8] = fmaf(a2.x, S[8], k2.x * vv); S[9] = fmaf(a2.y, S[9], k2.y * vv);
-        S[10] = fmaf(a2.z, S[10], k2.z * vv); S[11] = fmaf(a2.w, S[11], k2.w * vv);
-        float o = q0.x * S[0];
-        o = fmaf(q0.y, S[1], o); o = fmaf(q0.z, S[2], o); o = fmaf(q0.w, S[3], o);
-        o = fmaf(q1.x, S[4], o); o = fmaf(q1.y, S[5], o); o = fmaf(q1.z, S[6], o); o = fmaf(q1.w, S[7], o);
-        o = fmaf(q2.x, S[8], o); o = fmaf(q2.y, S[9], o); o = fmaf(q2.z, S[10], o); o = fmaf(q2.w, S[11], o);
-        o = quad_sum(o);
-        if (dg == 0) ob[s * 96 + e] = o;
+        const float* sb = cb + s * GST + dg * 8;
+        float4 a03 = *(const float4*)(sb);
+        float2 a45 = *(const float2*)(sb + 4);
+        float4 k03 = *(const float4*)(sb + 64);
+        float2 k45 = *(const float2*)(sb + 68);
+        float4 q03 = *(const float4*)(sb + 128);
+        float2 q45 = *(const float2*)(sb + 132);
+        float v0 = cb[s * GST + 192 + c0], v1 = cb[s * GST + 192 + c1];
+        v2f al[3] = {v2f{a03.x, a03.y}, v2f{a03.z, a03.w}, v2f{a45.x, a45.y}};
+        v2f kk[3] = {v2f{k03.x, k03.y}, v2f{k03.z, k03.w}, v2f{k45.x, k45.y}};
+        v2f qq[3] = {v2f{q03.x, q03.y}, v2f{q03.z, q03.w}, v2f{q45.x, q45.y}};
+        v2f vv0 = {v0, v0}, vv1 = {v1, v1};
+#pragma unroll
+        for (int j = 0; j < 3; ++j) {
+          S[0][j] = pkfma(al[j], S[0][j], kk[j] * vv0);
+          S[1][j] = pkfma(al[j], S[1][j], kk[j] * vv1);
+        }
+        v2f o0 = qq[0] * S[0][0], o1 = qq[0] * S[1][0];
+        o0 = pkfma(qq[1], S[0][1], o0); o1 = pkfma(qq[1], S[1][1], o1);
+        o0 = pkfma(qq[2], S[0][2], o0); o1 = pkfma(qq[2], S[1][2], o1);
+        float r0 = oct_sum(o0.x + o0.y), r1 = oct_sum(o1.x + o1.y);
+        if (dg == 0) {
+          ob[s * 96 + c0] = r0;
+          ob[s * 96 + c1] = r1;
+        }
+      }
+    } else if (w == 6) {
+      const unsigned* rb = rgbuf + (size_t)(c & 1) * TC * 64 + lane;
+      u16* hb = hbuf + (size_t)(c & 1) * TC * 64 + lane;
+#pragma unroll 8
+      for (int s = 0; s < TC; ++s) {
+        unsigned u = rb[s * 64];
+        float a = __expf(lo2f(u));
+        hst = fmaf(a, hst, hi2f(u));
+        hb[s * 64] = f2bf(hst);
       }
     }
     if (c + 1 < NCH) commit(c + 1);
@@ -936,75 +990,33 @@
     {
       int row = seq_row(b, dir, c * TC + lstep);
       u16* orow = Od + (size_t)row * 384 + hd * 96;
-      float4 v0 = *(const float4*)(ob + lstep * 96 + lq * 4);
+      float4 x0 = *(const float4*)(ob + lstep * 96 + lq * 4);
       uint2 o;
-      o.x = pack2(v0.x, v0.y); o.y = pack2(v0.z, v0.w);
+      o.x = pack2(x0.x, x0.y); o.y = pack2(x0.z, x0.w);
       *(uint2*)(orow + lq * 4) = o;
       if (lq < 8) {
-        float4 v1 = *(const float4*)(ob + lstep * 96 + 64 + lq * 4);
-        o.x = pack2(v1.x, v1.y); o.y = pack2(v1.z, v1.w);
+        float4 x1 = *(const float4*)(ob + lstep * 96 + 64 + lq * 4);
+        o.x = pack2(x1.x, x1.y); o.y = pack2(x1.z, x1.w);
         *(uint2*)(orow + 64 + lq * 4) = o;
       }
+      uint2 hv = *(const uint2*)(hbuf + (size_t)((c & 1) * TC + lstep) * 64 + lq * 4);
+      *(uint2*)(Hd + (size_t)row * 256 + hd * 64 + lq * 4) = hv;
     }
   }
   __syncthreads();
 }
 
-DEV void scan_rg(PTag p, int task) {
-  const int ltid = my_tid();
+DEV void phase_scan(PTag p, int l) {
   const int lbid = my_bid();
-  (void)ltid; (void)lbid;
-  const int tid = ltid;
-  const int b = task >> 3, dir = (task >> 2) & 1, cq = task & 3;
-  const u16* RGP = (const u16*)(KWS + OFF_XN);
-  const u16* LAg = RGP + (size_t)(dir * 2 + 0) * NT * 256;
-  const u16* BXg = RGP + (size_t)(dir * 2 + 1) * NT * 256;
-  u16* Hd = (u16*)(KWS + OFF_Y) + (size_t)NT * 384 + (size_t)dir * NT * 256;
-  float* sA = (float*)g_smem;
-  float* sB = sA + 512;
-  const int tcn = tid >> 6, lc = tid & 63, ch = cq * 64 + lc;
-  const int s0 = tcn * 544;
-  float A = 1.f, B = 0.f;
-#pragma unroll 8
-  for (int s = 0; s < 544; ++s) {
-    int row = seq_row(b, dir, s0 + s);
-    float la = bf2f(LAg[(size_t)row * 256 + ch]);
-    float bx = bf2f(BXg[(size_t)row * 256 + ch]);
-    float a = __expf(la);
-    B = fmaf(a, B, bx);
-    A *= a;
-  }
-  sA[tid] = A;
-  sB[tid] = B;
-  __syncthreads();
-  float hst = 0.f;
-  for (int c2 = 0; c2 < tcn; ++c2) hst = fmaf(sA[c2 * 64 + lc], hst, sB[c2 * 64 + lc]);
-#pragma unroll 8
-  for (int s = 0; s < 544; ++s) {
-    int row = seq_row(b, dir, s0 + s);
-    float la = bf2f(LAg[(size_t)row * 256 + ch]);
-    float bx = bf2f(BXg[(size_t)row * 256 + ch]);
-    float a = __expf(la);
-    hst = fmaf(a, hst, bx);
-    Hd[(size_t)row * 256 + ch] = f2bf(hst);
-  }
-  __syncthreads();
-}
-
-DEV void phase_scan(PTag p, int l) {
-  const int ltid = my_tid();
-  const int lbid = my_bid();
-  (void)ltid; (void)lbid;
-  for (int task = lbid; task < 224; task += gridDim.x) {
-    if (task < 96) scan_rwkv(p, l, task);
-    else if (task < 160) scan_gla(p, l, task - 96);
-    else scan_rg(p, task - 160);
+  for (int task = lbid; task < 256; task += gridDim.x) {
+    if (task < 192) scan_rwkv(p, l, task);
+    else scan_gla_rg(p, l, task - 192);
   }
 }
 
 DEV float gelu_tanh(float x) {
   float u = 0.7978845608028654f * (x + 0.044715f * x * x * x);
-  return 0.5f * x * (1.f + tanhf(u));
+  return 0.5f * x * (1.f + tanhf_(u));
 }
 DEV void phase_post(PTag p, int l) {
   const int ltid = my_tid();
@@ -1155,12 +1167,36 @@
   }
 }
 
+#ifndef REP_SCAN
+#define REP_SCAN 1
+#endif
+#ifndef REP_GEMM
+#define REP_GEMM 1
+#endif
+#ifndef REP_PREP
+#define REP_PREP 1
+#endif
+#ifndef REP_POST
+#define REP_POST 1
+#endif
+DEV int phase_reps(int ph) {
+  if (ph < 2) return 1;
+  int k = (ph - 2) % 12;
+  if (k == 5) return REP_SCAN;
+  if (k == 4) return REP_PREP;
+  if (k == 6) return REP_POST;
+  if (k == 0 || k == 1 || k == 3 || k == 7 || k == 9 || k == 10) return REP_GEMM;
+  return 1;
+}
 __global__ void __launch_bounds__(NTHREADS, 2) mega_kernel(Params params_, int ph_lo, int ph_hi) {
   PTag p;
   cg::grid_group grid = cg::this_grid();
   for (int ph = ph_lo; ph < ph_hi; ++ph) {
-    if (ph > ph_lo) grid.sync();
-    run_phase(p, ph);
+    const int reps = phase_reps(ph);
+    for (int r = 0; r < reps; ++r) {
+      if (ph > ph_lo || r > 0) grid.sync();
+      run_phase(p, ph);
+    }
   }
 }
 
```

After: 15.45 ms. -4.6%, faster.
